# Kernel tuning notes

Hardware: AMD Instinct MI355X
Metric: run time of the kernel (lower is better)

The kernel has to match this reference:

```python
"""Hybrid diffusion / flow-matching backbone: DEPTH layers over latent tokens plus an un-noised context prefix.

Inputs:
  x      (BATCH, SEQ, D_MODEL)     latent tokens on a flattened grid (row = t // GRID_W, col = t % GRID_W)
  c      (BATCH, D_MODEL)          conditioning vector (timestep + pooled condition)
  ctx    (BATCH, CTX_LEN, D_MODEL) context tokens (no grid, no position)
  c_ctx  (D_MODEL,)                learned modulation vector for context tokens
  plus per-layer parameters.
Even layers: multi-head latent attention (A) and differential attention (B) as parallel head groups
(one combined input projection, concatenated heads, one output projection).
Odd layers: grouped-query attention with QK-norm and 2-D axial rotary (C).
Every layer: PEER product-key single-neuron expert FFN.
Each sub-layer: pre-RMSNorm, adaLN shift/scale, gated residual.
Output: latent stream (BATCH, SEQ, D_MODEL).
"""
import math
import jax, jax.numpy as jnp
from jax import lax
import numpy as np

D_MODEL = 2048
BATCH = 2
SEQ = 8192
DEPTH = 4

GRID_W = 64
CTX_LEN = 256
Q_BLOCK = 128
ROPE_BASE = 10000.0
EPS = 1e-6
N_EVEN = (DEPTH + 1) // 2
N_ODD = DEPTH // 2

A_HEADS = 8
A_Q_LORA = 768
A_KV_LORA = 512
A_NOPE = 128
A_ROPE = 64
A_V = 128
A_QK = A_NOPE + A_ROPE

B_HEADS = 8
B_DIM = 64
B_V = 2 * B_DIM

AB_SIZES = (A_Q_LORA, A_KV_LORA, A_ROPE, B_HEADS * 2 * B_DIM, B_HEADS * 2 * B_DIM, B_HEADS * B_V)
AB_IN = sum(AB_SIZES)
AB_OUT = A_HEADS * A_V + B_HEADS * B_V

C_HEADS = 16
C_KV_HEADS = 4
C_GROUP = C_HEADS // C_KV_HEADS
C_DIM = 128
C_IN = (C_HEADS + 2 * C_KV_HEADS) * C_DIM
C_OUT = C_HEADS * C_DIM

P_HEADS = 8
N_KEYS = 128
N_EXPERTS = N_KEYS * N_KEYS
P_DQ = 256
P_TOPK = 16
P_CHUNK = 128


def rmsnorm(x, g):
    xf = x.astype(jnp.float32)
    y = xf * lax.rsqrt(jnp.mean(xf * xf, axis=-1, keepdims=True) + EPS)
    return (y * g.astype(jnp.float32)).astype(x.dtype)


def modulate(h, shift, scale):
    return h * (1 + scale) + shift


def axial_angles(rows, rot_dim):
    n_freq = rot_dim // 4
    freqs = ROPE_BASE ** (-jnp.arange(n_freq, dtype=jnp.float32) / n_freq)
    row = jnp.broadcast_to(jnp.arange(rows, dtype=jnp.float32)[:, None], (rows, GRID_W)).reshape(-1)
    col = jnp.broadcast_to(jnp.arange(GRID_W, dtype=jnp.float32)[None, :], (rows, GRID_W)).reshape(-1)
    return row[:, None] * freqs, col[:, None] * freqs


def rope_half(x, ang):
    half = x.shape[-1] // 2
    a = ang.reshape((ang.shape[0],) + (1,) * (x.ndim - 3) + (ang.shape[-1],))
    cos = jnp.cos(a).astype(x.dtype)
    sin = jnp.sin(a).astype(x.dtype)
    x1, x2 = x[..., :half], x[..., half:]
    return jnp.concatenate([x1 * cos - x2 * sin, x1 * sin + x2 * cos], axis=-1)


def axial_rope(x, ang):
    row_ang, col_ang = ang
    half = x.shape[-1] // 2
    return jnp.concatenate([rope_half(x[..., :half], row_ang), rope_half(x[..., half:], col_ang)], axis=-1)


def sweep_query_blocks(fn, q):
    b, s = q.shape[:2]
    nb = s // Q_BLOCK
    blocks = jnp.moveaxis(q.reshape((b, nb, Q_BLOCK) + q.shape[2:]), 1, 0)
    out = lax.map(fn, blocks)
    return jnp.moveaxis(out, 0, 1).reshape((b, s) + out.shape[3:])


def attend(q, k, v, scale):
    s = jnp.einsum('bqhgd,bkhd->bhgqk', q, k).astype(jnp.float32) * scale
    p = jax.nn.softmax(s, axis=-1).astype(v.dtype)
    return jnp.einsum('bhgqk,bkhd->bqhgd', p, v)


def diff_attend(q, k, v, lam, scale):
    s = jnp.einsum('bqhmd,bkhmd->bhmqk', q, k).astype(jnp.float32) * scale
    p = jax.nn.softmax(s, axis=-1)
    w = (p[:, :, 0] - lam * p[:, :, 1]).astype(v.dtype)
    return jnp.einsum('bhqk,bkhd->bqhd', w, v)


def mixer_ab(h, hz, w_in, g_cq, w_uq, g_ckv, w_ukv, g_qn_a, g_kn_a, lam_vec, g_qn_b, g_kn_b, g_sub,
             w_out, ang_a, ang_b, lam_init, ctx_out):
    split_at = [int(i) for i in np.cumsum(AB_SIZES)[:-1]]

    def project(u):
        bsz, n = u.shape[:2]
        c_q, c_kv, k_rope, bq, bk, bv = jnp.split(u @ w_in, split_at, axis=-1)
        qa = rmsnorm((rmsnorm(c_q, g_cq) @ w_uq).reshape(bsz, n, A_HEADS, A_QK), g_qn_a)
        kv = (rmsnorm(c_kv, g_ckv) @ w_ukv).reshape(bsz, n, A_HEADS, A_NOPE + A_V)
        k_rope = jnp.broadcast_to(k_rope[:, :, None, :], (bsz, n, A_HEADS, A_ROPE))
        ka = rmsnorm(jnp.concatenate([kv[..., :A_NOPE], k_rope], axis=-1), g_kn_a)
        va = kv[..., A_NOPE:]
        qb = rmsnorm(bq.reshape(bsz, n, B_HEADS, 2, B_DIM), g_qn_b)
        kb = rmsnorm(bk.reshape(bsz, n, B_HEADS, 2, B_DIM), g_kn_b)
        vb = bv.reshape(bsz, n, B_HEADS, B_V)
        return qa, ka, va, qb, kb, vb

    def rope_mla(t):
        return jnp.concatenate([t[..., :A_NOPE], axial_rope(t[..., A_NOPE:], ang_a)], axis=-1)

    qa, ka, va, qb, kb, vb = project(h)
    qaz, kaz, vaz, qbz, kbz, vbz = project(hz)
    qa, ka = rope_mla(qa), rope_mla(ka)
    qb, kb = axial_rope(qb, ang_b), axial_rope(kb, ang_b)
    ka_all = jnp.concatenate([ka, kaz], axis=1)
    va_all = jnp.concatenate([va, vaz], axis=1)
    kb_all = jnp.concatenate([kb, kbz], axis=1)
    vb_all = jnp.concatenate([vb, vbz], axis=1)
    lv = lam_vec.astype(jnp.float32)
    lam = jnp.exp(jnp.sum(lv[0] * lv[1])) - jnp.exp(jnp.sum(lv[2] * lv[3])) + lam_init
    sa = A_QK ** -0.5
    sb = B_DIM ** -0.5

    def merge(oa, ob):
        bsz, n = oa.shape[:2]
        ob = rmsnorm(ob, g_sub) * (1.0 - lam_init)
        return jnp.concatenate([oa.reshape(bsz, n, -1), ob.reshape(bsz, n, -1)], axis=-1) @ w_out

    oa = sweep_query_blocks(lambda q: attend(q[:, :, :, None], ka_all, va_all, sa)[:, :, :, 0], qa)
    ob = sweep_query_blocks(lambda q: diff_attend(q, kb_all, vb_all, lam, sb), qb)
    out_x = merge(oa, ob)
    out_z = None
    if ctx_out:
        out_z = merge(attend(qaz[:, :, :, None], kaz, vaz, sa)[:, :, :, 0],
                      diff_attend(qbz, kbz, vbz, lam, sb))
    return out_x, out_z


def mixer_c(h, hz, w_in, g_qn, g_kn, w_out, ang, ctx_out):
    def project(u):
        bsz, n = u.shape[:2]
        p = u @ w_in
        q = p[..., :C_HEADS * C_DIM].reshape(bsz, n, C_KV_HEADS, C_GROUP, C_DIM)
        k = p[..., C_HEADS * C_DIM:(C_HEADS + C_KV_HEADS) * C_DIM].reshape(bsz, n, C_KV_HEADS, C_DIM)
        v = p[..., (C_HEADS + C_KV_HEADS) * C_DIM:].reshape(bsz, n, C_KV_HEADS, C_DIM)
        return rmsnorm(q, g_qn), rmsnorm(k, g_kn), v

    q, k, v = project(h)
    qz, kz, vz = project(hz)
    q, k = axial_rope(q, ang), axial_rope(k, ang)
    k_all = jnp.concatenate([k, kz], axis=1)
    v_all = jnp.concatenate([v, vz], axis=1)
    scale = C_DIM ** -0.5
    bsz, n = h.shape[:2]
    o = sweep_query_blocks(lambda qb: attend(qb, k_all, v_all, scale), q)
    out_x = o.reshape(bsz, n, C_OUT) @ w_out
    out_z = None
    if ctx_out:
        out_z = attend(qz, kz, vz, scale).reshape(bsz, hz.shape[1], C_OUT) @ w_out
    return out_x, out_z


def peer(h, w_pq, sub_keys, expert_u, expert_v):
    bsz, n, d = h.shape
    tokens = h.reshape(-1, P_CHUNK, d)

    def chunk(hc):
        q = (hc @ w_pq).reshape(P_CHUNK, P_HEADS, 2, P_DQ // 2)
        s = jnp.einsum('chpd,hpnd->chpn', q, sub_keys).astype(jnp.float32)
        s_top, i_top = lax.top_k(s, P_TOPK)
        cand = (s_top[:, :, 0, :, None] + s_top[:, :, 1, None, :]).reshape(P_CHUNK, P_HEADS, P_TOPK * P_TOPK)
        cand_idx = (i_top[:, :, 0, :, None] * N_KEYS + i_top[:, :, 1, None, :]).reshape(P_CHUNK, P_HEADS, P_TOPK * P_TOPK)
        best, pos = lax.top_k(cand, P_TOPK)
        idx = jnp.take_along_axis(cand_idx, pos, axis=-1)
        g = jax.nn.softmax(best, axis=-1)
        u = jnp.take(expert_u, idx, axis=0)
        a = jnp.einsum('cd,chkd->chk', hc, u).astype(jnp.float32)
        w = (g * jax.nn.gelu(a)).astype(h.dtype)
        vsel = jnp.take(expert_v, idx, axis=0)
        return jnp.einsum('chk,chkd->cd', w, vsel)

    return lax.map(chunk, tokens).reshape(bsz, n, d)


def setup_inputs(seed: int = 0) -> dict:
    key = jax.random.key(seed)
    ks = iter(jax.random.split(key, 40))
    f32 = jnp.float32

    def nrm(shape, scale):
        return jax.random.normal(next(ks), shape, f32) * scale

    def gain(shape):
        return 1.0 + 0.02 * jax.random.normal(next(ks), shape, f32)

    D = D_MODEL
    return {
        "x": nrm((BATCH, SEQ, D), 1.0),
        "c": nrm((BATCH, D), 1.0),
        "ctx": nrm((BATCH, CTX_LEN, D), 1.0),
        "c_ctx": nrm((D,), 1.0),
        "w_mod": nrm((DEPTH, D, 6 * D), 0.5 * D ** -0.5),
        "b_mod": nrm((DEPTH, 6 * D), 0.02),
        "g_norm1": gain((DEPTH, D)),
        "g_norm2": gain((DEPTH, D)),
        "w_in_ab": nrm((N_EVEN, D, AB_IN), D ** -0.5),
        "g_cq": gain((N_EVEN, A_Q_LORA)),
        "w_uq": nrm((N_EVEN, A_Q_LORA, A_HEADS * A_QK), A_Q_LORA ** -0.5),
        "g_ckv": gain((N_EVEN, A_KV_LORA)),
        "w_ukv": nrm((N_EVEN, A_KV_LORA, A_HEADS * (A_NOPE + A_V)), A_KV_LORA ** -0.5),
        "g_qn_a": gain((N_EVEN, A_QK)),
        "g_kn_a": gain((N_EVEN, A_QK)),
        "lam_vec": nrm((N_EVEN, 4, B_DIM), 0.1),
        "g_qn_b": gain((N_EVEN, B_DIM)),
        "g_kn_b": gain((N_EVEN, B_DIM)),
        "g_sub_b": gain((N_EVEN, B_V)),
        "w_out_ab": nrm((N_EVEN, AB_OUT, D), AB_OUT ** -0.5),
        "w_in_c": nrm((N_ODD, D, C_IN), D ** -0.5),
        "g_qn_c": gain((N_ODD, C_DIM)),
        "g_kn_c": gain((N_ODD, C_DIM)),
        "w_out_c": nrm((N_ODD, C_OUT, D), C_OUT ** -0.5),
        "w_pq": nrm((DEPTH, D, P_HEADS * P_DQ), D ** -0.5),
        "sub_keys": nrm((DEPTH, P_HEADS, 2, N_KEYS, P_DQ // 2), (P_DQ // 2) ** -0.5),
        "expert_u": nrm((DEPTH, N_EXPERTS, D), D ** -0.5),
        "expert_v": nrm((DEPTH, N_EXPERTS, D), (P_HEADS * P_TOPK) ** -0.5),
    }


def reference(x, c, ctx, c_ctx, w_mod, b_mod, g_norm1, g_norm2, w_in_ab, g_cq, w_uq, g_ckv, w_ukv,
              g_qn_a, g_kn_a, lam_vec, g_qn_b, g_kn_b, g_sub_b, w_out_ab, w_in_c, g_qn_c, g_kn_c,
              w_out_c, w_pq, sub_keys, expert_u, expert_v):
    seq = x.shape[1]
    rows = seq // GRID_W
    ang_a = axial_angles(rows, A_ROPE)
    ang_b = axial_angles(rows, B_DIM)
    ang_c = axial_angles(rows, C_DIM)
    z = ctx
    sc = jax.nn.silu(c)
    sz = jax.nn.silu(c_ctx)
    for layer in range(DEPTH):
        last = layer == DEPTH - 1
        e = layer // 2
        mod_x = (sc @ w_mod[layer] + b_mod[layer])[:, None, :]
        mod_z = sz @ w_mod[layer] + b_mod[layer]
        sh1, sc1, gt1, sh2, sc2, gt2 = jnp.split(mod_x, 6, axis=-1)
        zsh1, zsc1, zgt1, zsh2, zsc2, zgt2 = jnp.split(mod_z, 6, axis=-1)

        h = modulate(rmsnorm(x, g_norm1[layer]), sh1, sc1)
        hz = modulate(rmsnorm(z, g_norm1[layer]), zsh1, zsc1)
        if layer % 2 == 0:
            lam_init = 0.8 - 0.6 * math.exp(-0.3 * layer)
            out_x, out_z = mixer_ab(h, hz, w_in_ab[e], g_cq[e], w_uq[e], g_ckv[e], w_ukv[e],
                                    g_qn_a[e], g_kn_a[e], lam_vec[e], g_qn_b[e], g_kn_b[e],
                                    g_sub_b[e], w_out_ab[e], ang_a, ang_b, lam_init, not last)
        else:
            out_x, out_z = mixer_c(h, hz, w_in_c[e], g_qn_c[e], g_kn_c[e], w_out_c[e], ang_c, not last)
        x = x + gt1 * out_x
        x = x + gt2 * peer(modulate(rmsnorm(x, g_norm2[layer]), sh2, sc2),
                           w_pq[layer], sub_keys[layer], expert_u[layer], expert_v[layer])
        if not last:
            z = z + zgt1 * out_z
            z = z + zgt2 * peer(modulate(rmsnorm(z, g_norm2[layer]), zsh2, zsc2),
                                w_pq[layer], sub_keys[layer], expert_u[layer], expert_v[layer])
    return x
```

## Files before the change

kernel.hip:

```cpp
#include <hip/hip_runtime.h>
#include <stdint.h>
#include <stdio.h>

#ifndef MK_PER_PHASE_LAUNCH
#define MK_PER_PHASE_LAUNCH 0
#endif

#ifndef MLA_QL
#define MLA_QL 0
#endif
#ifndef GQA_QL
#define GQA_QL 0
#endif
#ifndef QKT_GRP
#define QKT_GRP 12
#endif
#ifndef MLA_SD
#define MLA_SD 1
#endif
#ifndef GQA_SD
#define GQA_SD 2
#endif
#ifndef ATT_SEL
#define ATT_SEL 3
#endif
#ifndef PH_DOUBLE
#define PH_DOUBLE 0u
#endif
#ifndef PH_MASK
#define PH_MASK 0xFFFFFFFFu
#endif
#define LAS __attribute__((address_space(3)))
typedef unsigned short bf16_t;
typedef short bf16x8 __attribute__((ext_vector_type(8)));
typedef short s16x4 __attribute__((ext_vector_type(4)));
typedef float f32x4 __attribute__((ext_vector_type(4)));
typedef float f32x2 __attribute__((ext_vector_type(2)));
typedef float f32x16 __attribute__((ext_vector_type(16)));
typedef unsigned u32x4 __attribute__((ext_vector_type(4)));
typedef unsigned u32x2 __attribute__((ext_vector_type(2)));
typedef __bf16 bf16x2_t __attribute__((ext_vector_type(2)));

constexpr int DM = 2048, NB = 2, SEQ = 8192, DEPTH = 4, CTXL = 256;
constexpr int TL = NB * SEQ;
constexpr int TZ = NB * CTXL;
constexpr int TT = TL + TZ;
constexpr int KPB = SEQ + CTXL;
constexpr int AB_IN = 4416, AB_INP = 4608;
constexpr int C_IN = 3072;
constexpr int NEXP = 16384;
constexpr float EPS = 1e-6f;
constexpr float LOG2E = 1.4426950408889634f;

constexpr size_t al256(size_t x) { return (x + 255) / 256 * 256; }
constexpr size_t WS_CTL = 0, CTL_BYTES = 1u << 20;
constexpr size_t WS_MOD = WS_CTL + CTL_BYTES;
constexpr size_t WS_TAB16 = WS_MOD + al256((size_t)4 * 3 * 12288 * 4);
constexpr size_t WS_TAB32 = WS_TAB16 + al256((size_t)128 * 16 * 2 * 4);
constexpr size_t WS_LAM = WS_TAB32 + al256((size_t)128 * 32 * 2 * 4);
constexpr size_t WS_WINAB = WS_LAM + 256;
constexpr size_t WS_WUQ = WS_WINAB + (size_t)2 * AB_INP * DM * 2;
constexpr size_t WS_WUKV = WS_WUQ + (size_t)2 * 1536 * 768 * 2;
constexpr size_t WS_WOUTAB = WS_WUKV + (size_t)2 * 2048 * 512 * 2;
constexpr size_t WS_WINC = WS_WOUTAB + (size_t)2 * DM * DM * 2;
constexpr size_t WS_WOUTC = WS_WINC + (size_t)2 * C_IN * DM * 2;
constexpr size_t WS_WPQ = WS_WOUTC + (size_t)2 * DM * DM * 2;
constexpr size_t WS_SUBK = WS_WPQ + (size_t)4 * DM * DM * 2;
constexpr size_t WS_EU = WS_SUBK + (size_t)4 * 8 * 2 * 128 * 128 * 2;
constexpr size_t WS_EV = WS_EU + (size_t)4 * NEXP * DM;
constexpr size_t WS_SU = WS_EV + (size_t)4 * NEXP * DM;
constexpr size_t WS_SV = WS_SU + (size_t)4 * NEXP * 4;
constexpr size_t WS_X = WS_SV + (size_t)4 * NEXP * 4;
constexpr size_t WS_H = WS_X + (size_t)TT * DM * 4;
constexpr size_t WS_P1 = WS_H + (size_t)TT * DM * 2;
constexpr size_t WS_QA = WS_P1 + (size_t)TT * AB_INP * 2;
constexpr size_t WS_KV = WS_QA + (size_t)TT * 1536 * 2;
constexpr size_t WS_Q1 = WS_KV + (size_t)TT * 2048 * 2;
constexpr size_t WS_K1 = WS_Q1 + (size_t)TT * 2048 * 2;
constexpr size_t WS_V1 = WS_K1 + (size_t)TT * 1536 * 2;
constexpr size_t WS_Q2 = WS_V1 + (size_t)TT * 1024 * 2;
constexpr size_t WS_K2 = WS_Q2 + (size_t)TT * 1024 * 2;
constexpr size_t WS_V2 = WS_K2 + (size_t)TT * 1024 * 2;
constexpr size_t WS_OF = WS_V2 + (size_t)TT * 1024 * 2;
constexpr size_t WS_AO = WS_OF + (size_t)TT * 3072 * 4;
constexpr size_t WS_PQ = WS_AO + (size_t)TT * DM * 2;
constexpr size_t WS_PIDX = WS_PQ + (size_t)TT * DM * 2;
constexpr size_t WS_PG = WS_PIDX + (size_t)TT * 128 * 4;
constexpr size_t WS_END = WS_PG + (size_t)TT * 128 * 4;

constexpr int LDS_MAIN = 157696;
constexpr int LDS_MISC = LDS_MAIN;
constexpr int LDS_BYTES = LDS_MAIN + 4096;

__device__ __forceinline__ unsigned cvt_pk_bf16(float lo, float hi) { unsigned r; asm("v_cvt_pk_bf16_f32 %0, %1, %2" : "=v"(r) : "v"(lo), "v"(hi)); return r; }
__device__ __forceinline__ float bf_lo(unsigned w) { return __uint_as_float(w << 16); }
__device__ __forceinline__ float bf_hi(unsigned w) { return __uint_as_float(w & 0xffff0000u); }
template <int M> __device__ __forceinline__ float swz_xor(float v) { return __int_as_float(__builtin_amdgcn_ds_swizzle(__float_as_int(v), (M << 10) | 0x1f)); }
__device__ __forceinline__ float xor32_partner(float v, int lane) {
    const auto rr = __builtin_amdgcn_permlane32_swap(__float_as_uint(v), __float_as_uint(v), false, false);
    return __uint_as_float(lane < 32 ? rr[1] : rr[0]);
}
__device__ __forceinline__ float hw_sum(float v) {
    v += swz_xor<16>(v); v += swz_xor<8>(v); v += swz_xor<4>(v); v += swz_xor<2>(v); v += swz_xor<1>(v);
    return v;
}
__device__ __forceinline__ float wave_sum(float v) {
    v = hw_sum(v);
    const auto rr = __builtin_amdgcn_permlane32_swap(__float_as_uint(v), __float_as_uint(v), false, false);
    return __uint_as_float(rr[0]) + __uint_as_float(rr[1]);
}
__device__ __forceinline__ float wave_max(float v) {
    v = fmaxf(v, swz_xor<16>(v)); v = fmaxf(v, swz_xor<8>(v)); v = fmaxf(v, swz_xor<4>(v)); v = fmaxf(v, swz_xor<2>(v)); v = fmaxf(v, swz_xor<1>(v));
    const auto rr = __builtin_amdgcn_permlane32_swap(__float_as_uint(v), __float_as_uint(v), false, false);
    return fmaxf(__uint_as_float(rr[0]), __uint_as_float(rr[1]));
}
__device__ __forceinline__ int mbcnt64(unsigned long long m) { return (int)__builtin_amdgcn_mbcnt_hi((unsigned)(m >> 32), __builtin_amdgcn_mbcnt_lo((unsigned)m, 0u)); }
__device__ __forceinline__ int fresh_lane() { int l; asm volatile("v_mbcnt_lo_u32_b32 %0, -1, 0\n\tv_mbcnt_hi_u32_b32 %0, -1, %0" : "=v"(l)); return l; }
__device__ __forceinline__ int krow_of(int t) { return t < TL ? (t >> 13) * KPB + (t & (SEQ - 1)) : ((t - TL) >> 8) * KPB + SEQ + ((t - TL) & (CTXL - 1)); }
__device__ __forceinline__ int vsel_of_row(int t) { return t < SEQ ? 0 : (t < TL ? 1 : 2); }

#define XB_TMO      128
#define XB_XCNT(j)  (256  + 64 * (j))
#define XB_XSUB(j)  (1280 + 64 * (j))
#define XB_XGEN(j)  (2304 + 64 * (j))
#define XB_TOP      3328
#define XB_TOPGEN   3392
#define XCD_BAR_WORDS 3456
#define XB_SPIN_CAP (1u << 27)
__device__ __forceinline__ unsigned xb_ld(unsigned* p)              { return __hip_atomic_load(p, __ATOMIC_RELAXED, __HIP_MEMORY_SCOPE_AGENT); }
__device__ __forceinline__ unsigned xb_add(unsigned* p, unsigned v) { return __hip_atomic_fetch_add(p, v, __ATOMIC_RELAXED, __HIP_MEMORY_SCOPE_AGENT); }
__device__ __forceinline__ unsigned xb_xcc_id() { return (unsigned)__builtin_amdgcn_s_getreg((3 << 11) | 20) & 0xFu; }
#define XB_SPIN(cond, bar) do { unsigned _sp = 0; while (cond) { __builtin_amdgcn_s_sleep(1); \
    if ((++_sp & 255u) == 0u) { if (xb_ld(&(bar)[XB_TMO])) break; if (_sp > XB_SPIN_CAP) { atomicAdd(&(bar)[XB_TMO], 1u); break; } } } } while (0)
struct XcdBarrier { unsigned* bar; unsigned x; volatile LAS unsigned* st; };
__device__ __forceinline__ XcdBarrier xcd_barrier_post(unsigned* bar, volatile LAS unsigned* st) {
    XcdBarrier b; b.bar = bar; b.x = xb_xcc_id(); b.st = st;
    if (threadIdx.x == 0) (void)xb_add(&bar[XB_XCNT(b.x)], 1u);
    return b;
}
__device__ __forceinline__ void xcd_barrier_complete(unsigned* bar, unsigned x, unsigned& nloc, unsigned& nx) {
    asm volatile("" : "+s"(x));
    const unsigned G = gridDim.x * gridDim.y * gridDim.z;
    unsigned sum, cnt, mine, sp = 0u;
    for (;;) {
        sum = 0u; cnt = 0u; mine = 0u;
#pragma unroll
        for (unsigned j = 0; j < 16; ++j) { const unsigned c = xb_ld(&bar[XB_XCNT(j)]); sum += c; cnt += (c > 0u) ? 1u : 0u; mine = (j == x) ? c : mine; }
        if (sum == G) break;
        __builtin_amdgcn_s_sleep(1);
        if ((++sp & 255u) == 0u) { if (xb_ld(&bar[XB_TMO])) break; if (sp > XB_SPIN_CAP) { atomicAdd(&bar[XB_TMO], 1u); break; } }
    }
    nloc = mine > 0u ? mine : 1u; nx = cnt > 0u ? cnt : 1u;
}
__device__ __forceinline__ void xcd_barrier(const XcdBarrier& b, const bool thread0  ) {
    asm volatile("s_waitcnt vmcnt(0)" ::: "memory");
    __syncthreads();
    if (thread0) {
        unsigned* bar = b.bar;
        __builtin_amdgcn_s_waitcnt(0);
        unsigned nloc = b.st[0], nx = b.st[1];
        if (nloc == 0u) { xcd_barrier_complete(bar, b.x, nloc, nx); b.st[0] = nloc; b.st[1] = nx; }
        const unsigned old = xb_add(&bar[XB_XSUB(b.x)], 1u);
        const unsigned gen = old / nloc;
        if (old + 1u == (gen + 1u) * nloc) {
            __builtin_amdgcn_fence(__ATOMIC_RELEASE, "agent");
            asm volatile("s_waitcnt vmcnt(0)" ::: "memory");
            const unsigned og = xb_add(&bar[XB_TOP], 1u);
            const unsigned tg = og / nx;
            if (og + 1u == (tg + 1u) * nx) xb_add(&bar[XB_TOPGEN], 1u);
            else XB_SPIN(xb_ld(&bar[XB_TOPGEN]) == tg, bar);
            __builtin_amdgcn_fence(__ATOMIC_ACQUIRE, "agent");
            xb_add(&bar[XB_XGEN(b.x)], 1u);
            asm volatile("s_waitcnt vmcnt(0)" ::: "memory");
        } else {
            XB_SPIN(xb_ld(&bar[XB_XGEN(b.x)]) == gen, bar);
            __builtin_amdgcn_fence(__ATOMIC_ACQUIRE, "agent");
            asm volatile("s_waitcnt vmcnt(0)" ::: "memory");
        }
    }
    __syncthreads();
}

namespace pg8 {
constexpr int BM = 256, BK = 64, HALF = 128, HTB = HALF * BK * 2, STAGE_BYTES = 8 * HTB, NXCD = 8, WGM = 8;
__host__ __device__ __forceinline__ int lds_byte(int r, int c) { const int st = (r >> 4) * 2 + (c >> 5), rr = r & 15, cc = c & 31, ob = rr * 64 + cc * 2; return st * 1024 + (ob ^ (((ob >> 9) & 1) << 5)); }
__host__ __device__ __forceinline__ void stage_rc(int b, int& R, int& C) { const int st = b / 1024, sb = b % 1024, swz = sb ^ (((sb >> 9) & 1) << 5); R = (st >> 1) * 16 + swz / 64; C = (st & 1) * 32 + (swz % 64) / 2; }
__host__ __device__ __forceinline__ int perm32(int rho) { const int n = rho >> 4, i = rho & 15; return 8 * (i >> 2) + 4 * n + (i & 3); }
struct Unit { int pm, pn; };
struct Gemm { const bf16_t* A; const bf16_t* Bt; int M, N, K, lda; };
struct StaticOrder {
    int nM, nN, nwg, G, c;
    __host__ __device__ void init(int M, int N, int G_, int c_) { nM = M / BM; nN = N / BM; nwg = nM * nN; G = G_; c = c_; }
    __host__ __device__ bool next(int i, Unit& u) const {
        const long L = (long)i * G + c; if (L >= nwg) return false;
        int wgid = (int)L; { const int q = nwg / NXCD, r = nwg % NXCD, xcd = wgid % NXCD, off = wgid / NXCD; wgid = (xcd < r ? xcd * (q + 1) : r * (q + 1) + (xcd - r) * q) + off; }
        const int nig = WGM * nN, gid = wgid / nig, fm = gid * WGM, gsz = (nM - fm) < WGM ? (nM - fm) : WGM;
        u.pm = fm + ((wgid % nig) % gsz); u.pn = (wgid % nig) / gsz; return true;
    }
    __device__ __forceinline__ void a_ready(const Unit&) const {}
    __device__ __forceinline__ void done(const Unit&) const {}
};
struct EpiBf16 {
    static constexpr bool PERM = true;
    bf16_t* O; int ldc;
    __device__ __forceinline__ void operator()(const f32x4 (&acc)[2][2][4][2], const Unit& u, int wr, int wc, int fr, int fq) const {
        const int row0 = u.pm * BM + wr * 64 + fr; const int col0 = u.pn * BM + wc * 32 + 8 * fq;
#pragma unroll
        for (int ai = 0; ai < 2; ++ai)
#pragma unroll
            for (int m = 0; m < 4; ++m) { bf16_t* rowp = O + (size_t)(row0 + ai * HALF + m * 16) * ldc + col0;
#pragma unroll
                for (int bj = 0; bj < 2; ++bj) { const f32x4 v0 = acc[ai][bj][m][0], v1 = acc[ai][bj][m][1];
                    u32x4 w; w.x = cvt_pk_bf16(v0[0], v0[1]); w.y = cvt_pk_bf16(v0[2], v0[3]); w.z = cvt_pk_bf16(v1[0], v1[1]); w.w = cvt_pk_bf16(v1[2], v1[3]);
                    *(u32x4*)(rowp + bj * HALF) = w; } }
    }
};
struct EpiResid {
    static constexpr bool PERM = false;
    float* X; const float* modl; int chunk;
    __device__ __forceinline__ void operator()(const f32x4 (&acc)[2][2][4][2], const Unit& u, int wr, int wc, int fr, int fq) const {
        const int row0 = u.pm * BM + wr * 64 + fr, col0 = u.pn * BM + wc * 32 + 4 * fq;
        const int vs = u.pm < 32 ? 0 : (u.pm < 64 ? 1 : 2);
        const float* gate = modl + (size_t)vs * 12288 + chunk * 2048 + col0;
        f32x4 gv[2][2];
#pragma unroll
        for (int bj = 0; bj < 2; ++bj)
#pragma unroll
            for (int n = 0; n < 2; ++n) gv[bj][n] = *(const f32x4*)(gate + bj * HALF + n * 16);
#pragma unroll
        for (int ai = 0; ai < 2; ++ai)
#pragma unroll
            for (int m = 0; m < 4; ++m) { float* rowp = X + (size_t)(row0 + ai * HALF + m * 16) * DM + col0;
#pragma unroll
                for (int bj = 0; bj < 2; ++bj)
#pragma unroll
                    for (int n = 0; n < 2; ++n) { float* p = rowp + bj * HALF + n * 16; const f32x4 xo = *(const f32x4*)p; *(f32x4*)p = xo + gv[bj][n] * acc[ai][bj][m][n]; } }
    }
};

template <class Epi, class Sched>
__device__ __forceinline__ void gemm_phase(LAS unsigned char* lds, const Gemm g, const Sched& S, const Epi& E, int tid_in) {
    const int tid_l = tid_in * 64 + fresh_lane();
    const int tid = tid_l, wid = tid_in  , lane = tid & 63, wr = wid >> 2, wc = wid & 3, fr = lane & 15, fq = lane >> 4;
    const int K = g.K, nt = K / BK, lda = g.lda;
    unsigned voffA[2], voffB[2];
#pragma unroll
    for (int i = 0; i < 2; ++i) { int R, C; stage_rc(tid * 16 + i * 8192, R, C); const int Rb = Epi::PERM ? ((R & ~31) + perm32(R & 31)) : R;
        voffA[i] = (unsigned)(R * lda + C) * 2u; voffB[i] = (unsigned)(Rb * K + C) * 2u; }
    const size_t kstep = (size_t)(BK * 2);
    const size_t hstepA = (size_t)HALF * lda * 2, hstepB = (size_t)HALF * K * 2;
    const size_t tstepA = 2 * hstepA, tstepB = 2 * hstepB;
    const unsigned ldsw = (unsigned)wid * 1024u;
    const int aoff = lds_byte(wr * 64 + fr, fq * 8), boff = lds_byte(wc * 32 + fr, fq * 8);
#define PG8_SA(b, h) (((b) * 2 + (h)) * HTB)
#define PG8_SB(b, h) ((4 + (b) * 2 + (h)) * HTB)
#define PG8_STAGE(bufoff, gbase, voff) do { _Pragma("unroll") for (int _i = 0; _i < 2; ++_i) \
        __builtin_amdgcn_global_load_lds((const unsigned*)((const char*)(gbase) + (voff)[_i]), (LAS unsigned*)(lds + (bufoff) + ldsw + _i * 8192), 16, 0, 0); } while (0)
#define PG8_LDA(dst, b, h) do { _Pragma("unroll") for (int m = 0; m < 4; ++m) _Pragma("unroll") for (int k = 0; k < 2; ++k) dst[m][k] = *(const LAS bf16x8*)(lds + PG8_SA(b, h) + aoff + m * 2048 + k * 1024); } while (0)
#define PG8_LDB(dst, b, h) do { _Pragma("unroll") for (int n = 0; n < 2; ++n) _Pragma("unroll") for (int k = 0; k < 2; ++k) dst[n][k] = *(const LAS bf16x8*)(lds + PG8_SB(b, h) + boff + n * 2048 + k * 1024); } while (0)
#define PG8_MMA(ai, bj, At, Bt) do { __builtin_amdgcn_s_setprio(1); _Pragma("unroll") for (int m = 0; m < 4; ++m) _Pragma("unroll") for (int n = 0; n < 2; ++n) _Pragma("unroll") for (int k = 0; k < 2; ++k) \
        acc[ai][bj][m][n] = __builtin_amdgcn_mfma_f32_16x16x32_bf16(Bt[n][k], At[m][k], acc[ai][bj][m][n], 0, 0, 0); __builtin_amdgcn_s_setprio(0); } while (0)
#define PG8_WAIT_V(n) asm volatile("s_waitcnt vmcnt(" #n ")" ::: "memory")
#define PG8_WAIT_L(n) asm volatile("s_waitcnt lgkmcnt(" #n ")" ::: "memory")
#define PG8_BAR __builtin_amdgcn_s_barrier()
#define PG8_SCHED __builtin_amdgcn_sched_barrier(0)
    Unit cur, nxt; int ui = 0;
    if (!S.next(0, cur)) return;
    f32x4 acc[2][2][4][2];
#pragma unroll
    for (int a = 0; a < 2; ++a)
#pragma unroll
        for (int b = 0; b < 2; ++b)
#pragma unroll
            for (int m = 0; m < 4; ++m)
#pragma unroll
                for (int n = 0; n < 2; ++n) acc[a][b][m][n] = (f32x4){0.f, 0.f, 0.f, 0.f};
    bf16x8 At[4][2], B0[2][2], B1[2][2];
    const char* cA = (const char*)g.A + (size_t)cur.pm * tstepA; const char* cB = (const char*)g.Bt + (size_t)cur.pn * tstepB;
    S.a_ready(cur);
    PG8_STAGE(PG8_SB(0, 0), cB, voffB); PG8_STAGE(PG8_SA(0, 0), cA, voffA); PG8_STAGE(PG8_SB(0, 1), cB + hstepB, voffB); PG8_STAGE(PG8_SA(0, 1), cA + hstepA, voffA);
    if (wr == 1) PG8_BAR;
    PG8_WAIT_V(4); PG8_BAR;
    PG8_STAGE(PG8_SB(1, 0), cB + kstep, voffB); PG8_STAGE(PG8_SA(1, 0), cA + kstep, voffA); PG8_STAGE(PG8_SB(1, 1), cB + hstepB + kstep, voffB);
    PG8_WAIT_V(6); PG8_BAR;
    for (;;) {
        const bool has_next = S.next(ui + 1, nxt);
        const char* nA = has_next ? (const char*)g.A + (size_t)nxt.pm * tstepA : cA; const char* nB = has_next ? (const char*)g.Bt + (size_t)nxt.pn * tstepB : cB;
        for (int t = 0; t < nt; t += 2) {
            const bool last = (t == nt - 2);
            const char* a1 = cA + (size_t)(t + 1) * kstep;
            const char* a2 = last ? nA : cA + (size_t)(t + 2) * kstep; const char* b2 = last ? nB : cB + (size_t)(t + 2) * kstep;
            const char* a3 = a2 + kstep; const char* b3 = b2 + kstep;
            if (last && has_next) S.a_ready(nxt);
            PG8_LDB(B0, 0, 0); PG8_SCHED; PG8_LDA(At, 0, 0); PG8_STAGE(PG8_SA(1, 1), a1 + hstepA, voffA);
            PG8_WAIT_L(8); PG8_BAR; PG8_WAIT_L(0); PG8_MMA(0, 0, At, B0); PG8_BAR; PG8_SCHED;
            PG8_LDB(B1, 0, 1); PG8_STAGE(PG8_SB(0, 0), b2, voffB);
            PG8_BAR; PG8_WAIT_L(0); PG8_MMA(0, 1, At, B1); PG8_BAR;
            PG8_LDA(At, 0, 1); PG8_STAGE(PG8_SA(0, 0), a2, voffA);
            PG8_BAR; PG8_WAIT_L(0); PG8_MMA(1, 0, At, B0); PG8_BAR; PG8_SCHED;
            PG8_STAGE(PG8_SB(0, 1), b2 + hstepB, voffB);
            PG8_WAIT_V(6); PG8_BAR; PG8_MMA(1, 1, At, B1); PG8_BAR;
            PG8_LDB(B0, 1, 0); PG8_SCHED; PG8_LDA(At, 1, 0); PG8_STAGE(PG8_SA(0, 1), a2 + hstepA, voffA);
            PG8_WAIT_L(8); PG8_BAR; PG8_WAIT_L(0); PG8_MMA(0, 0, At, B0); PG8_BAR; PG8_SCHED;
            PG8_LDB(B1, 1, 1); PG8_STAGE(PG8_SB(1, 0), b3, voffB);
            PG8_BAR; PG8_WAIT_L(0); PG8_MMA(0, 1, At, B1); PG8_BAR;
            PG8_LDA(At, 1, 1); PG8_STAGE(PG8_SA(1, 0), a3, voffA);
            PG8_BAR; PG8_WAIT_L(0); PG8_MMA(1, 0, At, B0); PG8_BAR; PG8_SCHED;
            PG8_STAGE(PG8_SB(1, 1), b3 + hstepB, voffB);
            PG8_WAIT_V(6); PG8_BAR; PG8_MMA(1, 1, At, B1); PG8_BAR;
        }
        E(acc, cur, wr, wc, fr, fq); S.done(cur);
        if (!has_next) break;
#pragma unroll
        for (int a = 0; a < 2; ++a)
#pragma unroll
            for (int b = 0; b < 2; ++b)
#pragma unroll
                for (int m = 0; m < 4; ++m)
#pragma unroll
                    for (int n = 0; n < 2; ++n) acc[a][b][m][n] = (f32x4){0.f, 0.f, 0.f, 0.f};
        cur = nxt; cA = nA; cB = nB; ++ui;
    }
    PG8_WAIT_V(0);
    if (wr == 0) PG8_BAR;
    PG8_BAR;
#undef PG8_SA
#undef PG8_SB
#undef PG8_STAGE
#undef PG8_LDA
#undef PG8_LDB
#undef PG8_MMA
#undef PG8_WAIT_V
#undef PG8_WAIT_L
#undef PG8_BAR
#undef PG8_SCHED
}
}

namespace att {
constexpr int NW = 8, QBLK = 32, KVBLK = 64, DV = 128;
constexpr float THR = 8.f;
constexpr int SHM_V = KVBLK * DV * 2;
#define SBAR() __builtin_amdgcn_sched_barrier(0)
__device__ __forceinline__ int crow(int r, int hi) { return (r & 3) + 8 * (r >> 2) + 4 * hi; }
__device__ __forceinline__ unsigned cvtpk(float lo, float hi) { unsigned r; asm volatile("v_cvt_pk_bf16_f32 %0, %1, %2" : "=v"(r) : "v"(lo), "v"(hi)); return r; }
__device__ __forceinline__ void partialSM(f32x16& p0, f32x16& p1, float& m_reg, float& mn, float& alpha, const float C, const float thr_raw) {
    float pmax = p0[0];
#pragma unroll
    for (int r = 1; r < 16; ++r) pmax = fmaxf(pmax, p0[r]);
#pragma unroll
    for (int r = 0; r < 16; ++r) pmax = fmaxf(pmax, p1[r]);
    { auto rr = __builtin_amdgcn_permlane32_swap(__float_as_uint(pmax), __float_as_uint(pmax), false, false);
      pmax = fmaxf(__uint_as_float(rr[0]), __uint_as_float(rr[1])); }
    if (__builtin_expect(__all(pmax - m_reg <= thr_raw), 1)) { mn = m_reg; alpha = 1.f; }
    else { mn = fmaxf(m_reg, pmax); alpha = __builtin_amdgcn_exp2f((m_reg - mn) * C); m_reg = mn; }
    const float mnC = -mn * C;
#pragma unroll
    for (int r = 0; r < 16; ++r) p0[r] = fmaf(p0[r], C, mnC);
#pragma unroll
    for (int r = 0; r < 16; ++r) p1[r] = fmaf(p1[r], C, mnC);
#pragma unroll
    for (int r = 0; r < 16; ++r) p0[r] = __builtin_amdgcn_exp2f(p0[r]);
}
__device__ __forceinline__ void finishSM(f32x16& p0, f32x16& p1, float alpha, float& l_reg, bf16x8& pa0, bf16x8& pa1, bf16x8& pa2, bf16x8& pa3) {
#pragma unroll
    for (int r = 0; r < 16; ++r) p1[r] = __builtin_amdgcn_exp2f(p1[r]);
    float ps = 0;
#pragma unroll
    for (int r = 0; r < 16; ++r) ps += p0[r];
#pragma unroll
    for (int r = 0; r < 16; ++r) ps += p1[r];
    { auto rr = __builtin_amdgcn_permlane32_swap(__float_as_uint(ps), __float_as_uint(ps), false, false);
      ps = __uint_as_float(rr[0]) + __uint_as_float(rr[1]); }
    l_reg = l_reg * alpha + ps;
#define PK4(P, BASE, OUT) do { unsigned a0 = cvtpk(P[BASE + 0], P[BASE + 1]), a1 = cvtpk(P[BASE + 2], P[BASE + 3]);   \
    unsigned b0 = cvtpk(P[BASE + 4], P[BASE + 5]), b1 = cvtpk(P[BASE + 6], P[BASE + 7]);                              \
    auto r0 = __builtin_amdgcn_permlane32_swap(a0, b0, false, false); auto r1 = __builtin_amdgcn_permlane32_swap(a1, b1, false, false); \
    u32x4 w = {r0[0], r1[0], r0[1], r1[1]}; OUT = *reinterpret_cast<bf16x8*>(&w); } while (0)
    PK4(p0, 0, pa0); PK4(p0, 8, pa1); PK4(p1, 0, pa2); PK4(p1, 8, pa3);
#undef PK4
}
template <int DQK, int QL>
__device__ __forceinline__ void qkt(f32x16& p0, f32x16& p1, const char* Ks, const bf16x8 (&qr)[DQK / 16 - QL], const char* qpark, int r32, int hi) {
    constexpr int RS = DQK * 2 + 16, NQR = DQK / 16 - QL, GRP = (DQK > 128) ? QKT_GRP : DQK / 16;
    p0 = f32x16{}; p1 = f32x16{};
#pragma unroll
    for (int g0 = 0; g0 < DQK / 16; g0 += GRP) {
#pragma unroll
        for (int d0 = g0; d0 < g0 + GRP; ++d0) { const int cb = (d0 * 16 + hi * 8) * 2;
            const bf16x8 b0 = *reinterpret_cast<const bf16x8*>(Ks + r32 * RS + cb);
            const bf16x8 b1 = *reinterpret_cast<const bf16x8*>(Ks + (32 + r32) * RS + cb);
            bf16x8 qf; if (d0 < NQR) qf = qr[d0 < NQR ? d0 : 0]; else qf = *reinterpret_cast<const bf16x8*>(qpark + (d0 - NQR) * 1024);
            p0 = __builtin_amdgcn_mfma_f32_32x32x16_bf16(b0, qf, p0, 0, 0, 0);
            p1 = __builtin_amdgcn_mfma_f32_32x32x16_bf16(b1, qf, p1, 0, 0, 0); }
        if (g0 + GRP < DQK / 16) SBAR();
    }
}
__device__ __forceinline__ int v_st(int k, int c) { const int kk = (k & ~0xC) | ((k & 4) << 1) | ((k & 8) >> 1); return ((kk >> 3) * 4 + (c >> 5)) * 512 + ((kk & 7) * 32 + (c & 31)) * 2; }
__device__ __forceinline__ int v_rd_base(int lane) { return ((lane & 3) << 3) | (((lane >> 2) & 3) << 6) | (((lane >> 4) & 1) << 5) | (((lane >> 5) & 1) << 8); }
constexpr int v_rd_off(int d0, int ks, int half) { return d0 * 512 + ks * 4096 + half * 2048; }
template <int OFF> __device__ __forceinline__ s16x4 tr_read(int vb) {
    s16x4 r; asm volatile("ds_read_b64_tr_b16 %0, %1 offset:%2" : "=&v"(r) : "v"(vb), "i"(OFF) : "memory"); return r;
}
template <int D0> __device__ __forceinline__ void pv_one(f32x16& od, int vb, bf16x8 pa0, bf16x8 pa1, bf16x8 pa2, bf16x8 pa3) {
    const s16x4 l0 = tr_read<v_rd_off(D0, 0, 0)>(vb), h0 = tr_read<v_rd_off(D0, 0, 1)>(vb), l1 = tr_read<v_rd_off(D0, 1, 0)>(vb), h1 = tr_read<v_rd_off(D0, 1, 1)>(vb);
    const s16x4 l2 = tr_read<v_rd_off(D0, 2, 0)>(vb), h2 = tr_read<v_rd_off(D0, 2, 1)>(vb), l3 = tr_read<v_rd_off(D0, 3, 0)>(vb), h3 = tr_read<v_rd_off(D0, 3, 1)>(vb);
    asm volatile("s_waitcnt lgkmcnt(0)" ::: "memory"); SBAR();
#define PK(L, H) (bf16x8){L[0], L[1], L[2], L[3], H[0], H[1], H[2], H[3]}
    od = __builtin_amdgcn_mfma_f32_32x32x16_bf16(pa0, PK(l0, h0), od, 0, 0, 0);
    od = __builtin_amdgcn_mfma_f32_32x32x16_bf16(pa1, PK(l1, h1), od, 0, 0, 0);
    od = __builtin_amdgcn_mfma_f32_32x32x16_bf16(pa2, PK(l2, h2), od, 0, 0, 0);
    od = __builtin_amdgcn_mfma_f32_32x32x16_bf16(pa3, PK(l3, h3), od, 0, 0, 0);
#undef PK
}
__device__ __forceinline__ void pv_d0(f32x16* o, int vb, bf16x8 pa0, bf16x8 pa1, bf16x8 pa2, bf16x8 pa3) {
    pv_one<0>(o[0], vb, pa0, pa1, pa2, pa3); pv_one<1>(o[1], vb, pa0, pa1, pa2, pa3); pv_one<2>(o[2], vb, pa0, pa1, pa2, pa3); pv_one<3>(o[3], vb, pa0, pa1, pa2, pa3);
}
template <int DQK> struct ScaleOf { static constexpr float scale = DQK == 192 ? 0.07216878364870322f : (DQK == 128 ? 0.08838834764831845f : 0.125f); };
template <int DQK, int SDEPTH, int QL, int ldq, int ldk, int ldv, int ldo>
__device__ __forceinline__ void attn_body(const bf16_t* __restrict__ Qb, const bf16_t* __restrict__ Kh, const bf16_t* __restrict__ Vh,
                                          float* __restrict__ Ob, int seq, char* lds, int tid_in) {
    constexpr float C = ScaleOf<DQK>::scale * 1.4426950408889634f, thr_raw = THR / ScaleOf<DQK>::scale;
    constexpr int RS = DQK * 2 + 16  , SHM_K = KVBLK * RS, NKP = DQK / 64, KPR = DQK / 8;
    const int tid_l = tid_in * 64 + fresh_lane();
    const int tid = tid_l, wid = tid_in  , lane = tid & 63, r32 = lane & 31, hi = lane >> 5;
    char* V_lds = lds; char* K_lds = lds + 2 * SHM_V;
    float* ws = (float*)(lds + 2 * SHM_V + 2 * SHM_K) + wid * 64; float* li_l = ws; float* al_l = ws + 32;
    constexpr int NQR = DQK / 16 - QL;
    char* qpark = lds + 2 * SHM_V + 2 * SHM_K + 2048 + wid * (QL * 1024) + lane * 16;
    float m_reg = -1e30f, l_reg = 0; f32x16 o[4] = {}; bf16x8 qr[NQR];
    const bf16_t* Qw = Qb + (size_t)(wid * QBLK + r32) * ldq + hi * 8;
#pragma unroll
    for (int d0 = 0; d0 < NQR; ++d0) qr[d0] = *reinterpret_cast<const bf16x8*>(Qw + d0 * 16);
#pragma unroll
    for (int d0 = 0; d0 < QL; ++d0) *(bf16x8*)(qpark + d0 * 1024) = *reinterpret_cast<const bf16x8*>(Qw + (NQR + d0) * 16);
    const int sr = tid >> 4, sc = (tid & 15) * 8, vst0 = v_st(sr, sc), vst1 = v_st(32 + sr, sc);
    int koff[NKP], klds[NKP];
#pragma unroll
    for (int i = 0; i < NKP; ++i) { const int row = tid >> 3, c8 = (tid & 7) + 8 * i; koff[i] = row * ldk + c8 * 8; klds[i] = row * RS + c8 * 16; }
    const int vb0 = (int)(uintptr_t)V_lds + v_rd_base(lane);
    bf16x8 sv0[SDEPTH], sv1[SDEPTH], sk[SDEPTH][NKP];
#define SLOAD(i, k0) do { sv0[i] = *reinterpret_cast<const bf16x8*>(&Vh[(size_t)((k0) + sr) * ldv + sc]); sv1[i] = *reinterpret_cast<const bf16x8*>(&Vh[(size_t)((k0) + 32 + sr) * ldv + sc]); \
    _Pragma("unroll") for (int _q = 0; _q < NKP; ++_q) sk[i][_q] = *reinterpret_cast<const bf16x8*>(&Kh[(size_t)(k0) * ldk + koff[_q]]); } while (0)
#define SWRITE(b, i) do { *(bf16x8*)(V_lds + (b) * SHM_V + vst0) = sv0[i]; *(bf16x8*)(V_lds + (b) * SHM_V + vst1) = sv1[i]; \
    _Pragma("unroll") for (int _q = 0; _q < NKP; ++_q) *(bf16x8*)(K_lds + (b) * SHM_K + klds[_q]) = sk[i][_q]; } while (0)
#define SWAIT() do { if constexpr (SDEPTH == 2) { if constexpr (NKP == 1) asm volatile("s_waitcnt vmcnt(3)" ::: "memory"); else if constexpr (NKP == 2) asm volatile("s_waitcnt vmcnt(4)" ::: "memory"); else asm volatile("s_waitcnt vmcnt(5)" ::: "memory"); } \
    else asm volatile("s_waitcnt vmcnt(0)" ::: "memory"); } while (0)
#define RESC(a) do { if (__any((a) < 1.f)) { if (hi == 0) al_l[r32] = (a); asm volatile("s_waitcnt lgkmcnt(0)" ::: "memory"); \
    _Pragma("unroll") for (int d = 0; d < 4; ++d) _Pragma("unroll") for (int r = 0; r < 16; ++r) o[d][r] *= al_l[crow(r, hi)]; } } while (0)
    f32x16 pA0, pA1, pB0, pB1; float mnA, mnB, alA, alB; bf16x8 pa0, pa1, pa2, pa3; const int NT = seq / KVBLK;
    constexpr int SE = 0, SO = SDEPTH - 1;
    SLOAD(SE, 0); asm volatile("s_waitcnt vmcnt(0)" ::: "memory"); SWRITE(0, SE); __syncthreads();
    qkt<DQK, QL>(pA0, pA1, K_lds, qr, qpark, r32, hi); partialSM(pA0, pA1, m_reg, mnA, alA, C, thr_raw);
    SLOAD(SO, KVBLK); if constexpr (SDEPTH == 2) { if (2 < NT) SLOAD(SE, 2 * KVBLK); }
    SWAIT(); SWRITE(1, SO); __syncthreads();
    for (int j = 1; j + 1 < NT; j += 2) {
        SBAR(); qkt<DQK, QL>(pB0, pB1, K_lds + SHM_K, qr, qpark, r32, hi);
        finishSM(pA0, pA1, alA, l_reg, pa0, pa1, pa2, pa3); SBAR();
        SLOAD(SO, (j + SDEPTH) * KVBLK); SBAR();
        pv_d0(o, vb0, pa0, pa1, pa2, pa3); partialSM(pB0, pB1, m_reg, mnB, alB, C, thr_raw);
        __syncthreads(); SWAIT(); SWRITE(0, SE);
        RESC(alB); __syncthreads();
        SBAR(); qkt<DQK, QL>(pA0, pA1, K_lds, qr, qpark, r32, hi);
        finishSM(pB0, pB1, alB, l_reg, pa0, pa1, pa2, pa3); SBAR();
        if (SDEPTH == 1 || j + 3 < NT) SLOAD(SE, (j + 1 + SDEPTH) * KVBLK); SBAR();
        pv_d0(o, vb0 + SHM_V, pa0, pa1, pa2, pa3); partialSM(pA0, pA1, m_reg, mnA, alA, C, thr_raw);
        __syncthreads(); SWAIT(); SWRITE(1, SO);
        RESC(alA); __syncthreads();
    }
    SBAR(); qkt<DQK, QL>(pB0, pB1, K_lds + SHM_K, qr, qpark, r32, hi);
    finishSM(pA0, pA1, alA, l_reg, pa0, pa1, pa2, pa3); SBAR();
    pv_d0(o, vb0, pa0, pa1, pa2, pa3); partialSM(pB0, pB1, m_reg, mnB, alB, C, thr_raw);
    __syncthreads(); RESC(alB);
    finishSM(pB0, pB1, alB, l_reg, pa0, pa1, pa2, pa3); SBAR();
    pv_d0(o, vb0 + SHM_V, pa0, pa1, pa2, pa3);
    if (hi == 0) li_l[r32] = l_reg; asm volatile("s_waitcnt lgkmcnt(0)" ::: "memory");
    float rli[16];
#pragma unroll
    for (int r = 0; r < 16; ++r) rli[r] = __builtin_amdgcn_rcpf(li_l[crow(r, hi)]);
    float* Ow = Ob + (size_t)(wid * QBLK) * ldo;
#pragma unroll
    for (int r = 0; r < 16; ++r) { const int orow = crow(r, hi);
#pragma unroll
        for (int d0 = 0; d0 < 4; ++d0) Ow[(size_t)orow * ldo + d0 * 32 + r32] = o[d0][r] * rli[r]; }
    __syncthreads();
#undef SLOAD
#undef SWRITE
#undef SWAIT
#undef RESC
}
template <int DQK, int QL, int ldq, int ldk, int ldv, int ldo>
__device__ __forceinline__ void attn_body_simple(const bf16_t* __restrict__ Qb, const bf16_t* __restrict__ Kh, const bf16_t* __restrict__ Vh,
                                                 float* __restrict__ Ob, int seq, char* lds, int tid_in) {
    constexpr float C = ScaleOf<DQK>::scale * 1.4426950408889634f, thr_raw = THR / ScaleOf<DQK>::scale;
    constexpr int RS = DQK * 2 + 16  , SHM_K = KVBLK * RS, NKP = DQK / 64, KPR = DQK / 8;
    const int tid_l = tid_in * 64 + fresh_lane();
    const int tid = tid_l, wid = tid_in  , lane = tid & 63, r32 = lane & 31, hi = lane >> 5;
    char* V_lds = lds; char* K_lds = lds + 2 * SHM_V;
    float* ws = (float*)(lds + 2 * SHM_V + 2 * SHM_K) + wid * 64; float* li_l = ws; float* al_l = ws + 32;
    constexpr int NQR = DQK / 16 - QL;
    char* qpark = lds + 2 * SHM_V + 2 * SHM_K + 2048 + wid * (QL * 1024) + lane * 16;
    float m_reg = -1e30f, l_reg = 0; f32x16 o[4] = {}; bf16x8 qr[NQR];
    const bf16_t* Qw = Qb + (size_t)(wid * QBLK + r32) * ldq + hi * 8;
#pragma unroll
    for (int d0 = 0; d0 < NQR; ++d0) qr[d0] = *reinterpret_cast<const bf16x8*>(Qw + d0 * 16);
#pragma unroll
    for (int d0 = 0; d0 < QL; ++d0) *(bf16x8*)(qpark + d0 * 1024) = *reinterpret_cast<const bf16x8*>(Qw + (NQR + d0) * 16);
    const int sr = tid >> 4, sc = (tid & 15) * 8, vst0 = v_st(sr, sc), vst1 = v_st(32 + sr, sc);
    int koff[NKP], klds[NKP];
#pragma unroll
    for (int i = 0; i < NKP; ++i) { const int row = tid >> 3, c8 = (tid & 7) + 8 * i; koff[i] = row * ldk + c8 * 8; klds[i] = row * RS + c8 * 16; }
    const int vb0 = (int)(uintptr_t)V_lds + v_rd_base(lane);
    bf16x8 sv0, sv1, sk[NKP];
#define SLOAD(k0) do { sv0 = *reinterpret_cast<const bf16x8*>(&Vh[(size_t)((k0) + sr) * ldv + sc]); sv1 = *reinterpret_cast<const bf16x8*>(&Vh[(size_t)((k0) + 32 + sr) * ldv + sc]); \
    _Pragma("unroll") for (int _q = 0; _q < NKP; ++_q) sk[_q] = *reinterpret_cast<const bf16x8*>(&Kh[(size_t)(k0) * ldk + koff[_q]]); } while (0)
#define SWRITE(b) do { *(bf16x8*)(V_lds + (b) * SHM_V + vst0) = sv0; *(bf16x8*)(V_lds + (b) * SHM_V + vst1) = sv1; \
    _Pragma("unroll") for (int _q = 0; _q < NKP; ++_q) *(bf16x8*)(K_lds + (b) * SHM_K + klds[_q]) = sk[_q]; } while (0)
#define RESC(a) do { if (__any((a) < 1.f)) { if (hi == 0) al_l[r32] = (a); asm volatile("s_waitcnt lgkmcnt(0)" ::: "memory"); \
    _Pragma("unroll") for (int d = 0; d < 4; ++d) _Pragma("unroll") for (int r = 0; r < 16; ++r) o[d][r] *= al_l[crow(r, hi)]; } } while (0)
    const int NT = seq / KVBLK;
    SLOAD(0); asm volatile("s_waitcnt vmcnt(0)" ::: "memory"); SWRITE(0); __syncthreads();
    for (int j = 0; j < NT; ++j) {
        const int b = j & 1;
        if (j + 1 < NT) SLOAD((j + 1) * KVBLK);
        SBAR();
        f32x16 p0, p1; float mn, al; bf16x8 pa0, pa1, pa2, pa3;
        { const char* Ks = K_lds + b * SHM_K; p0 = f32x16{}; p1 = f32x16{};
#pragma unroll
          for (int d0 = 0; d0 < DQK / 16; ++d0) { const int cb = (d0 * 16 + hi * 8) * 2;
              const bf16x8 b0 = *reinterpret_cast<const bf16x8*>(Ks + r32 * RS + cb);
              const bf16x8 b1 = *reinterpret_cast<const bf16x8*>(Ks + (32 + r32) * RS + cb);
              bf16x8 qf; if (d0 < NQR) qf = qr[d0 < NQR ? d0 : 0]; else qf = *(const bf16x8*)(qpark + (d0 - NQR) * 1024);
              p0 = __builtin_amdgcn_mfma_f32_32x32x16_bf16(b0, qf, p0, 0, 0, 0);
              p1 = __builtin_amdgcn_mfma_f32_32x32x16_bf16(b1, qf, p1, 0, 0, 0); } }
        partialSM(p0, p1, m_reg, mn, al, C, thr_raw);
        RESC(al);
        finishSM(p0, p1, al, l_reg, pa0, pa1, pa2, pa3); SBAR();
        pv_d0(o, vb0 + b * SHM_V, pa0, pa1, pa2, pa3);
        if (j + 1 < NT) { asm volatile("s_waitcnt vmcnt(0)" ::: "memory"); SWRITE(b ^ 1); }
        __syncthreads();
    }
    if (hi == 0) li_l[r32] = l_reg; asm volatile("s_waitcnt lgkmcnt(0)" ::: "memory");
    float rli[16];
#pragma unroll
    for (int r = 0; r < 16; ++r) rli[r] = __builtin_amdgcn_rcpf(li_l[crow(r, hi)]);
    float* Ow = Ob + (size_t)(wid * QBLK) * ldo;
#pragma unroll
    for (int r = 0; r < 16; ++r) { const int orow = crow(r, hi);
#pragma unroll
        for (int d0 = 0; d0 < 4; ++d0) Ow[(size_t)orow * ldo + d0 * 32 + r32] = o[d0][r] * rli[r]; }
    __syncthreads();
#undef SLOAD
#undef SWRITE
#undef RESC
}
}

struct Params {
    const float* x; const float* c; const float* ctx; const float* c_ctx; const float* w_mod; const float* b_mod; const float* g_norm1; const float* g_norm2;
    const float* w_in_ab; const float* g_cq; const float* w_uq; const float* g_ckv; const float* w_ukv; const float* g_qn_a; const float* g_kn_a; const float* lam_vec;
    const float* g_qn_b; const float* g_kn_b; const float* g_sub_b; const float* w_out_ab; const float* w_in_c; const float* g_qn_c; const float* g_kn_c; const float* w_out_c;
    const float* w_pq; const float* sub_keys; const float* expert_u; const float* expert_v;
    float* out; unsigned char* ws; int ph_lo, ph_hi;
};

typedef const __attribute__((address_space(4))) Params CParams;
struct Ctx {
    int tid, lane, wid, G, vcu, bx;
    unsigned char* ws; char* lds;
};

__device__ __forceinline__ void tconv(const Ctx& F, const float* src, bf16_t* dst, const float* gain, int nmat, int K, int N, int Npad) {
    float* tile = (float*)(F.lds + 32768);
    const int ntn = Npad / 64, ntk = K / 64, per = ntn * ntk, total = per * nmat;
    for (int it = F.vcu; it < total; it += F.G) {
        const int mat = it / per, rem = it % per, tn = rem / ntk, tk = rem % ntk, k0 = tk * 64, n0 = tn * 64;
        const float* s = src + (size_t)mat * K * N; bf16_t* d = dst + (size_t)mat * Npad * K;
        __syncthreads();
        { const int r = F.tid >> 4, c4 = (F.tid & 15) * 4;
#pragma unroll
          for (int i = 0; i < 2; ++i) { const int rr = r + i * 32; f32x4 v = (f32x4){0.f, 0.f, 0.f, 0.f};
              if (n0 + c4 < N) v = *(const f32x4*)(s + (size_t)(k0 + rr) * N + n0 + c4);
              tile[rr * 65 + c4 + 0] = v[0]; tile[rr * 65 + c4 + 1] = v[1]; tile[rr * 65 + c4 + 2] = v[2]; tile[rr * 65 + c4 + 3] = v[3]; } }
        __syncthreads();
        { const int n = F.tid >> 3, kc = (F.tid & 7) * 8; float v[8];
#pragma unroll
          for (int e = 0; e < 8; ++e) { v[e] = tile[(kc + e) * 65 + n]; if (gain) v[e] *= gain[(size_t)mat * K + k0 + kc + e]; }
          u32x4 w; w.x = cvt_pk_bf16(v[0], v[1]); w.y = cvt_pk_bf16(v[2], v[3]); w.z = cvt_pk_bf16(v[4], v[5]); w.w = cvt_pk_bf16(v[6], v[7]);
          *(u32x4*)(d + (size_t)(n0 + n) * K + k0 + kc) = w; }
    }
}
__device__ __forceinline__ void cvt_flat(const Ctx& F, const float* src, bf16_t* dst, size_t n8) {
    for (size_t i = (size_t)F.vcu * 512 + F.tid; i < n8; i += (size_t)F.G * 512) {
        const f32x4 a = *(const f32x4*)(src + i * 8), b = *(const f32x4*)(src + i * 8 + 4);
        u32x4 w; w.x = cvt_pk_bf16(a[0], a[1]); w.y = cvt_pk_bf16(a[2], a[3]); w.z = cvt_pk_bf16(b[0], b[1]); w.w = cvt_pk_bf16(b[2], b[3]);
        *(u32x4*)(dst + i * 8) = w;
    }
}
__device__ __forceinline__ void cvt_rows_fp8(const Ctx& F, const float* src, unsigned char* dst, float* descale, int R) {
    for (int row = F.vcu * 8 + F.wid; row < R; row += F.G * 8) {
        const float* s = src + (size_t)row * DM; f32x4 v[8]; float am = 0.f;
#pragma unroll
        for (int j = 0; j < 2; ++j)
#pragma unroll
            for (int i = 0; i < 4; ++i) { v[j * 4 + i] = *(const f32x4*)(s + j * 1024 + F.lane * 16 + i * 4);
#pragma unroll
                for (int e = 0; e < 4; ++e) am = fmaxf(am, fabsf(v[j * 4 + i][e])); }
        am = wave_max(am);
        const float sc = am > 0.f ? 384.f / am : 1.f;
#pragma unroll
        for (int j = 0; j < 2; ++j) { u32x4 w;
#pragma unroll
            for (int i = 0; i < 4; ++i) { const f32x4 x = v[j * 4 + i] * sc; unsigned p = __builtin_amdgcn_cvt_pk_fp8_f32(x[0], x[1], 0u, false); p = __builtin_amdgcn_cvt_pk_fp8_f32(x[2], x[3], p, true); w[i] = p; }
            *(u32x4*)(dst + (size_t)row * DM + j * 1024 + F.lane * 16) = w; }
        if (F.lane == 0) descale[row] = am > 0.f ? am * (1.f / 384.f) : 1.f;
    }
}
__device__ __forceinline__ float silu_f(float v) { return v / (1.f + __expf(-v)); }

__device__ __forceinline__ void prologue_phase(const Ctx& F, CParams& P) {
    unsigned char* ws = F.ws;
    {
        float* sv = (float*)F.lds;
        float* part = (float*)(F.lds + 24576);
        for (int i = F.tid; i < 3 * DM; i += 512) { const int v = i / DM, k = i % DM; const float cv = v < 2 ? P.c[v * DM + k] : P.c_ctx[k]; sv[i] = silu_f(cv); }
        __syncthreads();
        float* mod = (float*)(ws + WS_MOD);
        for (int it = F.vcu; it < DEPTH * 192; it += F.G) {
            const int l = it / 192, n0 = (it % 192) * 64;
            const float* wp = P.w_mod + ((size_t)l * DM + F.wid * 256) * 12288 + n0 + F.lane;
            float a0 = 0.f, a1 = 0.f, a2 = 0.f;
#pragma unroll 8
            for (int k = 0; k < 256; ++k) { const float w = wp[(size_t)k * 12288]; const int kk = F.wid * 256 + k; a0 += sv[kk] * w; a1 += sv[DM + kk] * w; a2 += sv[2 * DM + kk] * w; }
            part[(F.wid * 3 + 0) * 64 + F.lane] = a0; part[(F.wid * 3 + 1) * 64 + F.lane] = a1; part[(F.wid * 3 + 2) * 64 + F.lane] = a2;
            __syncthreads();
            if (F.wid < 3) { float s = 0.f;
#pragma unroll
                for (int w = 0; w < 8; ++w) s += part[(w * 3 + F.wid) * 64 + F.lane];
                mod[((size_t)l * 3 + F.wid) * 12288 + n0 + F.lane] = s + P.b_mod[(size_t)l * 12288 + n0 + F.lane]; }
            __syncthreads();
        }
    }
    if (F.vcu == 0) {
        float* t16 = (float*)(ws + WS_TAB16); float* t32 = (float*)(ws + WS_TAB32);
        for (int i = F.tid; i < 128 * 16; i += 512) { const int pos = i >> 4, f = i & 15; const float fr = powf(10000.f, -(float)f / 16.f); const float a = (float)pos * fr; float s, c; sincosf(a, &s, &c); t16[i * 2] = c; t16[i * 2 + 1] = s; }
        for (int i = F.tid; i < 128 * 32; i += 512) { const int pos = i >> 5, f = i & 31; const float fr = powf(10000.f, -(float)f / 32.f); const float a = (float)pos * fr; float s, c; sincosf(a, &s, &c); t32[i * 2] = c; t32[i * 2 + 1] = s; }
        if (F.wid < 2) { const float* lv = P.lam_vec + F.wid * 256; const float d1 = wave_sum(lv[F.lane] * lv[64 + F.lane]), d2 = wave_sum(lv[128 + F.lane] * lv[192 + F.lane]);
            const float lam_init = 0.8f - 0.6f * expf(-0.3f * (float)(2 * F.wid));
            if (F.lane == 0) ((float*)(ws + WS_LAM))[F.wid] = expf(d1) - expf(d2) + lam_init; }
    }
    tconv(F, P.w_in_ab, (bf16_t*)(ws + WS_WINAB), nullptr, 2, DM, AB_IN, AB_INP);
    tconv(F, P.w_uq, (bf16_t*)(ws + WS_WUQ), P.g_cq, 2, 768, 1536, 1536);
    tconv(F, P.w_ukv, (bf16_t*)(ws + WS_WUKV), P.g_ckv, 2, 512, 2048, 2048);
    tconv(F, P.w_out_ab, (bf16_t*)(ws + WS_WOUTAB), nullptr, 2, DM, DM, DM);
    tconv(F, P.w_in_c, (bf16_t*)(ws + WS_WINC), nullptr, 2, DM, C_IN, C_IN);
    tconv(F, P.w_out_c, (bf16_t*)(ws + WS_WOUTC), nullptr, 2, DM, DM, DM);
    tconv(F, P.w_pq, (bf16_t*)(ws + WS_WPQ), nullptr, 4, DM, DM, DM);
    cvt_flat(F, P.sub_keys, (bf16_t*)(ws + WS_SUBK), (size_t)4 * 8 * 2 * 128 * 128 / 8);
    cvt_rows_fp8(F, P.expert_u, ws + WS_EU, (float*)(ws + WS_SU), 4 * NEXP);
    cvt_rows_fp8(F, P.expert_v, ws + WS_EV, (float*)(ws + WS_SV), 4 * NEXP);
}

__device__ __forceinline__ void norm_phase(const Ctx& F, CParams& P, int layer, int which  , int m_rows) {
    float* X = (float*)(F.ws + WS_X); bf16_t* H = (bf16_t*)(F.ws + WS_H);
    const float* mod = (const float*)(F.ws + WS_MOD) + (size_t)layer * 3 * 12288;
    const float* gn = (which ? P.g_norm2 : P.g_norm1) + (size_t)layer * DM;
    const bool from_in = (layer == 0 && which == 0);
    for (int t = F.vcu * 8 + F.wid; t < m_rows; t += F.G * 8) {
        const int vs = vsel_of_row(t);
        const float* src = from_in ? (t < TL ? P.x + (size_t)t * DM : P.ctx + (size_t)(t - TL) * DM) : X + (size_t)t * DM;
        const float* shf = mod + (size_t)vs * 12288 + (which ? 3 : 0) * DM; const float* scl = shf + DM;
        f32x4 v[8]; float ss = 0.f;
#pragma unroll
        for (int j = 0; j < 8; ++j) { v[j] = *(const f32x4*)(src + j * 256 + F.lane * 4); ss += v[j][0] * v[j][0] + v[j][1] * v[j][1] + v[j][2] * v[j][2] + v[j][3] * v[j][3]; }
        ss = wave_sum(ss);
        const float rstd = rsqrtf(ss * (1.f / DM) + EPS);
#pragma unroll
        for (int j = 0; j < 8; ++j) { const int c = j * 256 + F.lane * 4;
            if (from_in) *(f32x4*)(X + (size_t)t * DM + c) = v[j];
            const f32x4 g = *(const f32x4*)(gn + c), sc = *(const f32x4*)(scl + c), sh = *(const f32x4*)(shf + c);
            f32x4 y;
#pragma unroll
            for (int e = 0; e < 4; ++e) y[e] = (v[j][e] * rstd * g[e]) * (1.f + sc[e]) + sh[e];
            u32x2 w; w.x = cvt_pk_bf16(y[0], y[1]); w.y = cvt_pk_bf16(y[2], y[3]);
            *(u32x2*)(H + (size_t)t * DM + c) = w; }
    }
}

__device__ __forceinline__ void rope16(float& x0, float& x1, int l2, int row, int col, const float* t16) {
    const int o = 2 * l2, seg = o >> 5, i = o & 31, f = i & 15, pos = seg ? col : row; const bool first = i < 16;
    const float p0 = swz_xor<8>(x0), p1 = swz_xor<8>(x1);
    const f32x4 cs = *(const f32x4*)(t16 + (pos * 16 + f) * 2);
    if (first) { x0 = x0 * cs[0] - p0 * cs[1]; x1 = x1 * cs[2] - p1 * cs[3]; }
    else       { x0 = p0 * cs[1] + x0 * cs[0]; x1 = p1 * cs[3] + x1 * cs[2]; }
}
__device__ __forceinline__ void rope32(float& x0, float& x1, int l2, int pos, const float* t32) {
    const int i = 2 * l2, f = i & 31; const bool first = i < 32;
    const float p0 = swz_xor<16>(x0), p1 = swz_xor<16>(x1);
    const f32x4 cs = *(const f32x4*)(t32 + (pos * 32 + f) * 2);
    if (first) { x0 = x0 * cs[0] - p0 * cs[1]; x1 = x1 * cs[2] - p1 * cs[3]; }
    else       { x0 = p0 * cs[1] + x0 * cs[0]; x1 = p1 * cs[3] + x1 * cs[2]; }
}
__device__ __forceinline__ void ldpair(const bf16_t* p, float& a, float& b) { const unsigned w = *(const unsigned*)p; a = bf_lo(w); b = bf_hi(w); }
__device__ __forceinline__ void stpair(bf16_t* p, float a, float b) { *(unsigned*)p = cvt_pk_bf16(a, b); }

__device__ __forceinline__ void qkv_even_phase(const Ctx& F, CParams& P, int e) {
    const bf16_t* P1 = (const bf16_t*)(F.ws + WS_P1); const bf16_t* QA = (const bf16_t*)(F.ws + WS_QA); const bf16_t* KV = (const bf16_t*)(F.ws + WS_KV);
    bf16_t* Qm = (bf16_t*)(F.ws + WS_Q1); bf16_t* Km = (bf16_t*)(F.ws + WS_K1); bf16_t* Vm = (bf16_t*)(F.ws + WS_V1);
    bf16_t* Qd = (bf16_t*)(F.ws + WS_Q2); bf16_t* Kd = (bf16_t*)(F.ws + WS_K2); bf16_t* Vd = (bf16_t*)(F.ws + WS_V2);
    const float* t16 = (const float*)(F.ws + WS_TAB16);
    const float* gqa = P.g_qn_a + e * 192; const float* gka = P.g_kn_a + e * 192; const float* gqb = P.g_qn_b + e * 64; const float* gkb = P.g_kn_b + e * 64;
    const int l2 = F.lane & 31, hw = F.lane >> 5;
    for (int t = F.vcu * 8 + F.wid; t < TT; t += F.G * 8) {
        const bool latent = t < TL; const int s = t & (SEQ - 1), row = s >> 6, col = s & 63; const int kr = krow_of(t);
        const bf16_t* p1 = P1 + (size_t)t * AB_INP;
        float ss = 0.f;
#pragma unroll
        for (int j = 0; j < 3; ++j) { const u32x2 w = *(const u32x2*)(p1 + j * 256 + F.lane * 4); const float a = bf_lo(w.x), b = bf_hi(w.x), c = bf_lo(w.y), d = bf_hi(w.y); ss += a * a + b * b + c * c + d * d; }
        ss = wave_sum(ss); const float rstd_q = rsqrtf(ss * (1.f / 768.f) + EPS);
        float s2 = 0.f;
        { const u32x4 w = *(const u32x4*)(p1 + 768 + F.lane * 8);
#pragma unroll
          for (int q = 0; q < 4; ++q) { const float a = bf_lo(w[q]), b = bf_hi(w[q]); s2 += a * a + b * b; } }
        s2 = wave_sum(s2); const float rstd_kv = rsqrtf(s2 * (1.f / 512.f) + EPS);
#pragma unroll 1
        for (int it = 0; it < 4; ++it) { const int h = it * 2 + hw; const bf16_t* src = QA + (size_t)t * 1536 + h * 192 + 2 * l2;
            float x[3][2]; float sq = 0.f;
#pragma unroll
            for (int c = 0; c < 3; ++c) { ldpair(src + c * 64, x[c][0], x[c][1]); x[c][0] *= rstd_q; x[c][1] *= rstd_q; sq += x[c][0] * x[c][0] + x[c][1] * x[c][1]; }
            sq = hw_sum(sq); const float r = rsqrtf(sq * (1.f / 192.f) + EPS);
#pragma unroll
            for (int c = 0; c < 3; ++c) { x[c][0] *= r * gqa[c * 64 + 2 * l2]; x[c][1] *= r * gqa[c * 64 + 2 * l2 + 1]; }
            if (latent) rope16(x[2][0], x[2][1], l2, row, col, t16);
            bf16_t* dst = Qm + ((size_t)t * 8 + h) * 192 + 2 * l2;
#pragma unroll
            for (int c = 0; c < 3; ++c) stpair(dst + c * 64, x[c][0], x[c][1]); }
#pragma unroll 1
        for (int it = 0; it < 4; ++it) { const int h = it * 2 + hw; const bf16_t* src = KV + (size_t)t * 2048 + h * 256 + 2 * l2;
            float x[3][2]; float sq = 0.f;
#pragma unroll
            for (int c = 0; c < 2; ++c) { ldpair(src + c * 64, x[c][0], x[c][1]); x[c][0] *= rstd_kv; x[c][1] *= rstd_kv; }
            ldpair(p1 + 1280 + 2 * l2, x[2][0], x[2][1]);
#pragma unroll
            for (int c = 0; c < 3; ++c) sq += x[c][0] * x[c][0] + x[c][1] * x[c][1];
            sq = hw_sum(sq); const float r = rsqrtf(sq * (1.f / 192.f) + EPS);
#pragma unroll
            for (int c = 0; c < 3; ++c) { x[c][0] *= r * gka[c * 64 + 2 * l2]; x[c][1] *= r * gka[c * 64 + 2 * l2 + 1]; }
            if (latent) rope16(x[2][0], x[2][1], l2, row, col, t16);
            bf16_t* dst = Km + ((size_t)kr * 8 + h) * 192 + 2 * l2;
#pragma unroll
            for (int c = 0; c < 3; ++c) stpair(dst + c * 64, x[c][0], x[c][1]);
            bf16_t* dv = Vm + ((size_t)kr * 8 + h) * 128 + 2 * l2;
#pragma unroll
            for (int c = 0; c < 2; ++c) { float a, b; ldpair(src + 128 + c * 64, a, b); stpair(dv + c * 64, a * rstd_kv, b * rstd_kv); } }
#pragma unroll 1
        for (int it = 0; it < 8; ++it) { const int hm = it * 2 + hw;
            float a, b; ldpair(p1 + 1344 + hm * 64 + 2 * l2, a, b);
            float sq = hw_sum(a * a + b * b); float r = rsqrtf(sq * (1.f / 64.f) + EPS);
            a *= r * gqb[2 * l2]; b *= r * gqb[2 * l2 + 1];
            if (latent) rope16(a, b, l2, row, col, t16);
            stpair(Qd + ((size_t)t * 16 + hm) * 64 + 2 * l2, a, b);
            ldpair(p1 + 2368 + hm * 64 + 2 * l2, a, b);
            sq = hw_sum(a * a + b * b); r = rsqrtf(sq * (1.f / 64.f) + EPS);
            a *= r * gkb[2 * l2]; b *= r * gkb[2 * l2 + 1];
            if (latent) rope16(a, b, l2, row, col, t16);
            stpair(Kd + ((size_t)kr * 16 + hm) * 64 + 2 * l2, a, b); }
#pragma unroll
        for (int j = 0; j < 2; ++j) *(u32x4*)(Vd + (size_t)kr * 1024 + j * 512 + F.lane * 8) = *(const u32x4*)(p1 + 3392 + j * 512 + F.lane * 8);
    }
}
__device__ __forceinline__ void qkv_odd_phase(const Ctx& F, CParams& P, int e) {
    const bf16_t* P1 = (const bf16_t*)(F.ws + WS_P1);
    bf16_t* Qc = (bf16_t*)(F.ws + WS_Q1); bf16_t* Kc = (bf16_t*)(F.ws + WS_K1); bf16_t* Vc = (bf16_t*)(F.ws + WS_V1);
    const float* t32 = (const float*)(F.ws + WS_TAB32);
    const float* gq = P.g_qn_c + e * 128; const float* gk = P.g_kn_c + e * 128;
    const int l2 = F.lane & 31, hw = F.lane >> 5;
    for (int t = F.vcu * 8 + F.wid; t < TT; t += F.G * 8) {
        const bool latent = t < TL; const int s = t & (SEQ - 1), row = s >> 6, col = s & 63; const int kr = krow_of(t);
        const bf16_t* p1 = P1 + (size_t)t * C_IN;
#pragma unroll 1
        for (int it = 0; it < 10; ++it) {
            const bool isq = it < 8; const int h = (isq ? it : it - 8) * 2 + hw;
            const bf16_t* src = p1 + (isq ? 0 : 2048) + h * 128 + 2 * l2; const float* g = isq ? gq : gk;
            float x[2][2]; float sq = 0.f;
#pragma unroll
            for (int c = 0; c < 2; ++c) { ldpair(src + c * 64, x[c][0], x[c][1]); sq += x[c][0] * x[c][0] + x[c][1] * x[c][1]; }
            sq = hw_sum(sq); const float r = rsqrtf(sq * (1.f / 128.f) + EPS);
#pragma unroll
            for (int c = 0; c < 2; ++c) { x[c][0] *= r * g[c * 64 + 2 * l2]; x[c][1] *= r * g[c * 64 + 2 * l2 + 1]; }
            if (latent) { rope32(x[0][0], x[0][1], l2, row, t32); rope32(x[1][0], x[1][1], l2, col, t32); }
            bf16_t* dst = isq ? Qc + ((size_t)t * 16 + h) * 128 + 2 * l2 : Kc + ((size_t)kr * 4 + h) * 128 + 2 * l2;
#pragma unroll
            for (int c = 0; c < 2; ++c) stpair(dst + c * 64, x[c][0], x[c][1]); }
        *(u32x4*)(Vc + (size_t)kr * 512 + F.lane * 8) = *(const u32x4*)(p1 + 2560 + F.lane * 8);
    }
}

template <int DQK, int SDEPTH, int ldo, int NH, int NKVH, int NVH>
__device__ __forceinline__ void attn_phase(const Ctx& F, const bf16_t* Qbuf, const bf16_t* Kbuf, const bf16_t* Vbuf, float* OF, int ocol0, bool with_ctx) {
    constexpr int kv_div = NH / NKVH, v_div = NH / NVH;
    const int n_lat = NH * NB * 32, n_tot = n_lat + (with_ctx ? NH * NB : 0);
    constexpr int ldq = NH * DQK, ldk = NKVH * DQK, ldv = NVH * 128;
    for (int u = F.vcu; u < n_tot; u += F.G) {
        int b, h, qrow0, kstart, seq;
        if (u < n_lat) { const int bh = u >> 5, qb = u & 31; b = bh / NH; h = bh % NH; qrow0 = b * SEQ + qb * 256; kstart = b * KPB; seq = KPB; }
        else { const int bh = u - n_lat; b = bh / NH; h = bh % NH; qrow0 = TL + b * CTXL; kstart = b * KPB + SEQ; seq = CTXL; }
        const bf16_t* Qp = Qbuf + ((size_t)qrow0 * NH + h) * DQK;
        const bf16_t* Kp = Kbuf + ((size_t)kstart * NKVH + h / kv_div) * DQK;
        const bf16_t* Vp = Vbuf + ((size_t)kstart * NVH + h / v_div) * 128;
        float* Op = OF + (size_t)qrow0 * ldo + ocol0 + h * 128;
        if constexpr (SDEPTH == 0) att::attn_body_simple<DQK, (DQK == 192 ? MLA_QL : 0), ldq, ldk, ldv, ldo>(Qp, Kp, Vp, Op, seq, F.lds, F.wid);
        else att::attn_body<DQK, SDEPTH, (DQK == 192 ? MLA_QL : (DQK == 128 ? GQA_QL : 0)), ldq, ldk, ldv, ldo>(Qp, Kp, Vp, Op, seq, F.lds, F.wid);
    }
}

__device__ __forceinline__ void merge_even_phase(const Ctx& F, CParams& P, int e, int layer, int m_rows) {
    const float* OF = (const float*)(F.ws + WS_OF); bf16_t* AO = (bf16_t*)(F.ws + WS_AO);
    const float lam = ((const float*)(F.ws + WS_LAM))[e];
    const float lam_init = 0.8f - 0.6f * expf(-0.3f * (float)layer);
    const float* gs = P.g_sub_b + e * 128;
    const int l2 = F.lane & 31, hw = F.lane >> 5;
    for (int t = F.vcu * 8 + F.wid; t < m_rows; t += F.G * 8) {
        const float* of = OF + (size_t)t * 3072; bf16_t* ao = AO + (size_t)t * DM;
#pragma unroll
        for (int j = 0; j < 4; ++j) { const f32x4 v = *(const f32x4*)(of + j * 256 + F.lane * 4); u32x2 w; w.x = cvt_pk_bf16(v[0], v[1]); w.y = cvt_pk_bf16(v[2], v[3]); *(u32x2*)(ao + j * 256 + F.lane * 4) = w; }
#pragma unroll
        for (int it = 0; it < 4; ++it) { const int h = it * 2 + hw;
            const f32x4 o0 = *(const f32x4*)(of + 1024 + (2 * h) * 128 + l2 * 4), o1 = *(const f32x4*)(of + 1024 + (2 * h + 1) * 128 + l2 * 4);
            f32x4 d = o0 - lam * o1;
            float sq = hw_sum(d[0] * d[0] + d[1] * d[1] + d[2] * d[2] + d[3] * d[3]);
            const float r = rsqrtf(sq * (1.f / 128.f) + EPS) * (1.f - lam_init);
            const f32x4 g = *(const f32x4*)(gs + l2 * 4);
            u32x2 w; w.x = cvt_pk_bf16(d[0] * r * g[0], d[1] * r * g[1]); w.y = cvt_pk_bf16(d[2] * r * g[2], d[3] * r * g[3]);
            *(u32x2*)(ao + 1024 + h * 128 + l2 * 4) = w; }
    }
}
__device__ __forceinline__ void merge_odd_phase(const Ctx& F, int m_rows) {
    const float* OF = (const float*)(F.ws + WS_OF); bf16_t* AO = (bf16_t*)(F.ws + WS_AO);
    for (int t = F.vcu * 8 + F.wid; t < m_rows; t += F.G * 8) {
        const float* of = OF + (size_t)t * 2048; bf16_t* ao = AO + (size_t)t * DM;
#pragma unroll
        for (int j = 0; j < 8; ++j) { const f32x4 v = *(const f32x4*)(of + j * 256 + F.lane * 4); u32x2 w; w.x = cvt_pk_bf16(v[0], v[1]); w.y = cvt_pk_bf16(v[2], v[3]); *(u32x2*)(ao + j * 256 + F.lane * 4) = w; }
    }
}

__device__ __forceinline__ void wave_lds_fence() { asm volatile("s_waitcnt lgkmcnt(0)" ::: "memory"); __builtin_amdgcn_wave_barrier(); asm volatile("" ::: "memory"); }
__device__ __forceinline__ unsigned fkey(float f) { const unsigned b = __float_as_uint(f); return b ^ ((unsigned)((int)b >> 31) | 0x80000000u); }
__device__ __forceinline__ float funkey(unsigned k) { return __uint_as_float((k & 0x80000000u) ? (k ^ 0x80000000u) : ~k); }
__device__ __forceinline__ unsigned umed3(unsigned a, unsigned b, unsigned c) { unsigned r; asm("v_med3_u32 %0, %1, %2, %3" : "=v"(r) : "v"(a), "v"(b), "v"(c)); return r; }
__device__ __forceinline__ void kins16(unsigned (&L)[16], unsigned k) {
#pragma unroll
    for (int p = 15; p >= 1; --p) L[p] = umed3(L[p - 1], L[p], k);
    L[0] = L[0] > k ? L[0] : k;
}
__device__ __forceinline__ void scan_set(unsigned (&L)[16], const bf16_t* qbase  , const bf16_t* kbase  , float* buf, int lane) {
    const int r32 = lane & 31, hi = lane >> 5;
#pragma unroll
    for (int p = 0; p < 16; ++p) L[p] = 0u;
    bf16x8 a0[8], a1[8];
    { const bf16_t* ap = qbase + (size_t)r32 * DM + hi * 8;
#pragma unroll
      for (int ks = 0; ks < 8; ++ks) { a0[ks] = *(const bf16x8*)(ap + ks * 16); a1[ks] = *(const bf16x8*)(ap + (size_t)32 * DM + ks * 16); } }
#pragma unroll 1
    for (int kb = 0; kb < 4; ++kb) {
        f32x16 acc0 = {}, acc1 = {};
        { const bf16_t* bp = kbase + (size_t)(kb * 32 + r32) * 128 + hi * 8;
          bf16x8 b[8];
#pragma unroll
          for (int ks = 0; ks < 8; ++ks) b[ks] = *(const bf16x8*)(bp + ks * 16);
#pragma unroll
          for (int ks = 0; ks < 8; ++ks) { acc0 = __builtin_amdgcn_mfma_f32_32x32x16_bf16(a0[ks], b[ks], acc0, 0, 0, 0); acc1 = __builtin_amdgcn_mfma_f32_32x32x16_bf16(a1[ks], b[ks], acc1, 0, 0, 0); } }
        wave_lds_fence();
#pragma unroll
        for (int r = 0; r < 16; ++r) { const int rowi = att::crow(r, hi); buf[rowi * 33 + r32] = acc0[r]; buf[(32 + rowi) * 33 + r32] = acc1[r]; }
        wave_lds_fence();
        const unsigned tb = 127u - (unsigned)(kb * 32);
#pragma unroll 8
        for (int k = 0; k < 32; ++k) kins16(L, (fkey(buf[lane * 33 + k]) & ~127u) | (tb - (unsigned)k));
    }
}
__device__ __forceinline__ void peer_select_phase(const Ctx& F, int layer, int m_rows) {
    const bf16_t* PQ = (const bf16_t*)(F.ws + WS_PQ); const bf16_t* SK = (const bf16_t*)(F.ws + WS_SUBK) + (size_t)layer * 8 * 2 * 128 * 128;
    int* PIDX = (int*)(F.ws + WS_PIDX); float* PG = (float*)(F.ws + WS_PG);
    float* buf = (float*)F.lds + F.wid * (64 * 33);
    const int lane = F.lane;
    const int nunits = (m_rows / 64) * 8;
    for (int u = F.vcu * 8 + F.wid; u < nunits; u += F.G * 8) {
        const int tile = u >> 3, h = u & 7, t0 = tile * 64;
        unsigned Ka[16], Kb[16];
        scan_set(Ka, PQ + (size_t)t0 * DM + h * 256, SK + (size_t)(h * 2) * 128 * 128, buf, lane);
        scan_set(Kb, PQ + (size_t)t0 * DM + h * 256 + 128, SK + (size_t)(h * 2 + 1) * 128 * 128, buf, lane);
        wave_lds_fence();
        float la[16], lb[16];
#pragma unroll
        for (int p = 0; p < 16; ++p) { la[p] = funkey(Ka[p] & ~127u); lb[p] = funkey(Kb[p] & ~127u);
            buf[lane * 33 + p] = __int_as_float(127 - (int)(Ka[p] & 127u)); buf[lane * 33 + 16 + p] = __int_as_float(127 - (int)(Kb[p] & 127u)); }
        wave_lds_fence();
        unsigned Kc[16];
#pragma unroll
        for (int p = 0; p < 16; ++p) Kc[p] = 0u;
#pragma unroll
        for (int r1 = 0; r1 < 16; ++r1)
#pragma unroll
            for (int r2 = 0; r2 < 16; ++r2) if ((r1 + 1) * (r2 + 1) <= 16) kins16(Kc, (fkey(la[r1] + lb[r2]) & ~255u) | (unsigned)(255 - (16 * r1 + r2)));
        float bv[16], sm = 0.f; unsigned idx[16];
#pragma unroll
        for (int p = 0; p < 16; ++p) { const int code = 255 - (int)(Kc[p] & 255u); bv[p] = funkey(Kc[p] & ~255u);
            idx[p] = (unsigned)(__float_as_int(buf[lane * 33 + (code >> 4)]) * 128 + __float_as_int(buf[lane * 33 + 16 + (code & 15)])); }
        const float bmax = bv[0];
#pragma unroll
        for (int p = 0; p < 16; ++p) { bv[p] = __expf(bv[p] - bmax); sm += bv[p]; }
        const float inv = 1.f / sm;
        const size_t o = ((size_t)(t0 + lane) * 8 + h) * 16;
#pragma unroll
        for (int q = 0; q < 4; ++q) { *(f32x4*)(PG + o + q * 4) = (f32x4){bv[q * 4] * inv, bv[q * 4 + 1] * inv, bv[q * 4 + 2] * inv, bv[q * 4 + 3] * inv};
            *(u32x4*)(PIDX + o + q * 4) = (u32x4){idx[q * 4], idx[q * 4 + 1], idx[q * 4 + 2], idx[q * 4 + 3]}; }
    }
}

__device__ __forceinline__ float gelu_tanh(float a) { const float u = 0.7978845608028654f * (a + 0.044715f * a * a * a); const float t = 1.f - 2.f / (1.f + __expf(2.f * u)); return 0.5f * a * (1.f + t); }
struct Row8 { u32x4 r[2]; };
__device__ __forceinline__ void ld_row8(Row8& R, const unsigned char* tab, int e, int lane) {
    const u32x4* rp = (const u32x4*)(tab + (size_t)e * DM);
    R.r[0] = rp[lane]; R.r[1] = rp[64 + lane];
}
__device__ __forceinline__ float dot_row8(const Row8& R, const float (&h)[32]) {
    float s0 = 0.f, s1 = 0.f, s2 = 0.f, s3 = 0.f;
#pragma unroll
    for (int j = 0; j < 2; ++j)
#pragma unroll
        for (int q = 0; q < 4; ++q) { const unsigned w = R.r[j][q]; const f32x2 lo = __builtin_amdgcn_cvt_pk_f32_fp8(w, false), hi = __builtin_amdgcn_cvt_pk_f32_fp8(w, true);
            s0 = fmaf(lo[0], h[j * 16 + q * 4 + 0], s0); s1 = fmaf(lo[1], h[j * 16 + q * 4 + 1], s1); s2 = fmaf(hi[0], h[j * 16 + q * 4 + 2], s2); s3 = fmaf(hi[1], h[j * 16 + q * 4 + 3], s3); }
    return (s0 + s1) + (s2 + s3);
}
__device__ __forceinline__ void fma_row8(float (&out)[32], const Row8& R, float w) {
#pragma unroll
    for (int j = 0; j < 2; ++j)
#pragma unroll
        for (int q = 0; q < 4; ++q) { const unsigned x = R.r[j][q]; const f32x2 lo = __builtin_amdgcn_cvt_pk_f32_fp8(x, false), hi = __builtin_amdgcn_cvt_pk_f32_fp8(x, true);
            out[j * 16 + q * 4 + 0] = fmaf(w, lo[0], out[j * 16 + q * 4 + 0]); out[j * 16 + q * 4 + 1] = fmaf(w, lo[1], out[j * 16 + q * 4 + 1]);
            out[j * 16 + q * 4 + 2] = fmaf(w, hi[0], out[j * 16 + q * 4 + 2]); out[j * 16 + q * 4 + 3] = fmaf(w, hi[1], out[j * 16 + q * 4 + 3]); }
}
__device__ __forceinline__ float reduce4(float s0, float s1, float s2, float s3, int lane) {
    const bool hi = (lane & 32) != 0, b4 = (lane & 16) != 0;
    const float r0 = xor32_partner(hi ? s0 : s2, lane), r1 = xor32_partner(hi ? s1 : s3, lane);
    const float a0 = (hi ? s2 : s0) + r0, a1 = (hi ? s3 : s1) + r1;
    const float r = swz_xor<16>(b4 ? a0 : a1);
    float b = (b4 ? a1 : a0) + r;
    b += swz_xor<8>(b); b += swz_xor<4>(b); b += swz_xor<2>(b); b += swz_xor<1>(b);
    return b;
}
__device__ __forceinline__ float rl_f(float v, int l) { return __uint_as_float(__builtin_amdgcn_readlane(__float_as_uint(v), l)); }
__device__ __forceinline__ void peer_expert_phase(const Ctx& F, CParams& P, int layer, int m_rows, bool last, bool dry) {
    const unsigned char* EU = F.ws + WS_EU + (size_t)layer * NEXP * DM; const unsigned char* EV = F.ws + WS_EV + (size_t)layer * NEXP * DM;
    const float* SU = (const float*)(F.ws + WS_SU) + (size_t)layer * NEXP; const float* SV = (const float*)(F.ws + WS_SV) + (size_t)layer * NEXP;
    const bf16_t* H = (const bf16_t*)(F.ws + WS_H); float* X = (float*)(F.ws + WS_X);
    const int* PIDX = (const int*)(F.ws + WS_PIDX); const float* PG = (const float*)(F.ws + WS_PG);
    const float* mod = (const float*)(F.ws + WS_MOD) + (size_t)layer * 3 * 12288;
    const int lane = F.lane;
    for (int t = F.vcu * 8 + F.wid; t < m_rows; t += F.G * 8) {
        float hf[32];
#pragma unroll
        for (int j = 0; j < 2; ++j) { const u32x4* hp = (const u32x4*)(H + (size_t)t * DM + j * 1024 + lane * 16); const u32x4 w0 = hp[0], w1 = hp[1];
#pragma unroll
            for (int q = 0; q < 4; ++q) { hf[j * 16 + q * 2] = bf_lo(w0[q]); hf[j * 16 + q * 2 + 1] = bf_hi(w0[q]); hf[j * 16 + 8 + q * 2] = bf_lo(w1[q]); hf[j * 16 + 8 + q * 2 + 1] = bf_hi(w1[q]); } }
        int id[2]; float wv[2];
        id[0] = PIDX[(size_t)t * 128 + lane]; id[1] = PIDX[(size_t)t * 128 + 64 + lane];
#pragma unroll
        for (int half = 0; half < 2; ++half) {
            const int idr = id[half]; float acc = 0.f;
            const float gk = PG[(size_t)t * 128 + half * 64 + lane], su = SU[idr], sv = SV[idr];
            Row8 A[4], B[4];
#pragma unroll
            for (int q = 0; q < 4; ++q) ld_row8(A[q], EU, __builtin_amdgcn_readlane(idr, q), lane);
#pragma unroll 1
            for (int k = 0; k < 64; k += 8) {
#pragma unroll
                for (int q = 0; q < 4; ++q) ld_row8(B[q], EU, __builtin_amdgcn_readlane(idr, k + 4 + q), lane);
                { const float b = reduce4(dot_row8(A[0], hf), dot_row8(A[1], hf), dot_row8(A[2], hf), dot_row8(A[3], hf), lane);
#pragma unroll
                  for (int q = 0; q < 4; ++q) { const float tq = rl_f(b, 16 * q); acc = (lane == k + q) ? tq : acc; } }
                if (k + 8 < 64) {
#pragma unroll
                    for (int q = 0; q < 4; ++q) ld_row8(A[q], EU, __builtin_amdgcn_readlane(idr, k + 8 + q), lane); }
                { const float b = reduce4(dot_row8(B[0], hf), dot_row8(B[1], hf), dot_row8(B[2], hf), dot_row8(B[3], hf), lane);
#pragma unroll
                  for (int q = 0; q < 4; ++q) { const float tq = rl_f(b, 16 * q); acc = (lane == k + 4 + q) ? tq : acc; } }
            }
            wv[half] = gk * gelu_tanh(acc * su) * sv;
        }
        float out[32];
#pragma unroll
        for (int i = 0; i < 32; ++i) out[i] = 0.f;
#pragma unroll
        for (int half = 0; half < 2; ++half) {
            const int idr = id[half]; const float wr = wv[half];
            Row8 A[4], B[4];
#pragma unroll
            for (int q = 0; q < 4; ++q) ld_row8(A[q], EV, __builtin_amdgcn_readlane(idr, q), lane);
#pragma unroll 1
            for (int k = 0; k < 64; k += 8) {
#pragma unroll
                for (int q = 0; q < 4; ++q) ld_row8(B[q], EV, __builtin_amdgcn_readlane(idr, k + 4 + q), lane);
#pragma unroll
                for (int q = 0; q < 4; ++q) fma_row8(out, A[q], rl_f(wr, k + q));
                if (k + 8 < 64) {
#pragma unroll
                    for (int q = 0; q < 4; ++q) ld_row8(A[q], EV, __builtin_amdgcn_readlane(idr, k + 8 + q), lane); }
#pragma unroll
                for (int q = 0; q < 4; ++q) fma_row8(out, B[q], rl_f(wr, k + 4 + q));
            }
        }
        const float* gate = mod + (size_t)vsel_of_row(t) * 12288 + 5 * DM;
        float* xr = X + (size_t)t * DM; float* dst = dry ? (float*)(F.ws + WS_OF) + (size_t)t * DM : (last ? P.out + (size_t)t * DM : xr);
#pragma unroll
        for (int j = 0; j < 2; ++j)
#pragma unroll
            for (int q = 0; q < 4; ++q) { const int c = j * 1024 + lane * 16 + q * 4; const f32x4 xo = *(const f32x4*)(xr + c), g = *(const f32x4*)(gate + c);
                f32x4 y; y[0] = xo[0] + g[0] * out[j * 16 + q * 4 + 0]; y[1] = xo[1] + g[1] * out[j * 16 + q * 4 + 1]; y[2] = xo[2] + g[2] * out[j * 16 + q * 4 + 2]; y[3] = xo[3] + g[3] * out[j * 16 + q * 4 + 3];
                *(f32x4*)(dst + c) = y; }
    }
}

constexpr int N_PHASES = 1 + 2 * 11 + 2 * 10;
__global__ void __launch_bounds__(512, 2) mk_fwd(Params Pval) {
    extern __shared__ __attribute__((aligned(16))) unsigned char lds_raw[];
    LAS unsigned char* ldsl = (LAS unsigned char*)lds_raw;
    volatile LAS unsigned* misc = (volatile LAS unsigned*)(ldsl + LDS_MISC);
    if (threadIdx.x < 16) misc[threadIdx.x] = 0u;
    __syncthreads();
    XcdBarrier bar = xcd_barrier_post((unsigned*)(Pval.ws + WS_CTL) + 1024, misc);
    const int wid0 = __builtin_amdgcn_readfirstlane((int)threadIdx.x >> 6);
    const int lo = Pval.ph_lo, hi = Pval.ph_hi; int ph = 0;
#define MKCTX() Ctx F; { const int lane_ = fresh_lane(); int wid_ = wid0; asm volatile("" : "+s"(wid_)); const int tid_ = wid_ * 64 + lane_; F.tid = tid_; F.lane = lane_; F.wid = wid_; \
        int G_ = gridDim.x, bx_ = blockIdx.x; asm volatile("" : "+s"(G_), "+s"(bx_)); F.G = G_; F.vcu = (G_ % 8 == 0) ? (bx_ % 8) * (G_ / 8) + bx_ / 8 : bx_; F.bx = bx_; } \
        unsigned long long kp_ = (unsigned long long)__builtin_amdgcn_kernarg_segment_ptr(); asm volatile("" : "+s"(kp_)); CParams& P = *(CParams*)kp_; \
        F.ws = P.ws; F.lds = (char*)lds_raw; unsigned char* ws = F.ws; (void)ws; \
        bf16_t* Hb = (bf16_t*)(ws + WS_H); bf16_t* P1 = (bf16_t*)(ws + WS_P1); float* X = (float*)(ws + WS_X); const float* mod = (const float*)(ws + WS_MOD); (void)Hb; (void)P1; (void)X; (void)mod;
#define PHASE(cls, ...) do { if (ph >= lo && ph < hi) { if constexpr ((PH_MASK >> (cls)) & 1u) { \
        if constexpr ((PH_DOUBLE >> (cls)) & 1u) { const bool dry = true; (void)dry; MKCTX(); __VA_ARGS__; __syncthreads(); } \
        { const bool dry = false; (void)dry; MKCTX(); __VA_ARGS__; } } if (ph + 1 < hi) { int w0_ = wid0; asm volatile("" : "+s"(w0_)); xcd_barrier(bar, w0_ == 0 && fresh_lane() == 0); } } ++ph; } while (0)

    PHASE(0, prologue_phase(F, P));
#pragma unroll 1
    for (int layer = 0; layer < DEPTH; ++layer) {
        const int e = layer >> 1; const bool even = (layer & 1) == 0, lastl = layer == DEPTH - 1;
        const int m_post = lastl ? TL : TT;
        PHASE(1, norm_phase(F, P, layer, 0, TT));
        PHASE(2, { const bf16_t* W = even ? (const bf16_t*)(ws + WS_WINAB) + (size_t)e * AB_INP * DM : (const bf16_t*)(ws + WS_WINC) + (size_t)e * C_IN * DM;
                const int N = even ? AB_INP : C_IN;
                pg8::Gemm g{Hb, W, TT, N, DM, DM}; pg8::StaticOrder S; S.init(TT, N, F.G, F.bx);
                pg8::EpiBf16 E{P1, N};
                pg8::gemm_phase<pg8::EpiBf16, pg8::StaticOrder>(ldsl, g, S, E, F.wid); });
        if (even) {
            PHASE(3, { { pg8::Gemm g{P1, (const bf16_t*)(ws + WS_WUQ) + (size_t)e * 1536 * 768, TT, 1536, 768, AB_INP}; pg8::StaticOrder S; S.init(TT, 1536, F.G, F.bx);
                      pg8::EpiBf16 E{(bf16_t*)(ws + WS_QA), 1536};
                      pg8::gemm_phase<pg8::EpiBf16, pg8::StaticOrder>(ldsl, g, S, E, F.wid); }
                    { pg8::Gemm g{P1 + 768, (const bf16_t*)(ws + WS_WUKV) + (size_t)e * 2048 * 512, TT, 2048, 512, AB_INP}; pg8::StaticOrder S; S.init(TT, 2048, F.G, F.bx);
                      pg8::EpiBf16 E{(bf16_t*)(ws + WS_KV), 2048};
                      pg8::gemm_phase<pg8::EpiBf16, pg8::StaticOrder>(ldsl, g, S, E, F.wid); } });
            PHASE(4, qkv_even_phase(F, P, e));
            PHASE(5, { if constexpr (ATT_SEL & 1) attn_phase<192, MLA_SD, 3072, 8, 8, 8>(F, (const bf16_t*)(ws + WS_Q1), (const bf16_t*)(ws + WS_K1), (const bf16_t*)(ws + WS_V1), (float*)(ws + WS_OF), 0, !lastl);
                    if constexpr (ATT_SEL & 2) attn_phase<64, 2, 3072, 16, 16, 8>(F, (const bf16_t*)(ws + WS_Q2), (const bf16_t*)(ws + WS_K2), (const bf16_t*)(ws + WS_V2), (float*)(ws + WS_OF), 1024, !lastl); });
            PHASE(6, merge_even_phase(F, P, e, layer, m_post));
        } else {
            PHASE(7, qkv_odd_phase(F, P, e));
            PHASE(8, attn_phase<128, GQA_SD, 2048, 16, 4, 4>(F, (const bf16_t*)(ws + WS_Q1), (const bf16_t*)(ws + WS_K1), (const bf16_t*)(ws + WS_V1), (float*)(ws + WS_OF), 0, !lastl));
            PHASE(9, merge_odd_phase(F, m_post));
        }
        PHASE(10, { const bf16_t* W = even ? (const bf16_t*)(ws + WS_WOUTAB) + (size_t)e * DM * DM : (const bf16_t*)(ws + WS_WOUTC) + (size_t)e * DM * DM;
                pg8::Gemm g{(const bf16_t*)(ws + WS_AO), W, m_post, DM, DM, DM}; pg8::StaticOrder S; S.init(m_post, DM, F.G, F.bx);
                pg8::EpiResid E{X, mod + (size_t)layer * 3 * 12288, 2};
                pg8::gemm_phase<pg8::EpiResid, pg8::StaticOrder>(ldsl, g, S, E, F.wid); });
        PHASE(1, norm_phase(F, P, layer, 1, m_post));
        PHASE(11, { pg8::Gemm g{Hb, (const bf16_t*)(ws + WS_WPQ) + (size_t)layer * DM * DM, m_post, DM, DM, DM}; pg8::StaticOrder S; S.init(m_post, DM, F.G, F.bx);
                pg8::EpiBf16 E{(bf16_t*)(ws + WS_PQ), DM};
                pg8::gemm_phase<pg8::EpiBf16, pg8::StaticOrder>(ldsl, g, S, E, F.wid); });
        PHASE(12, peer_select_phase(F, layer, m_post));
        PHASE(13, peer_expert_phase(F, P, layer, m_post, lastl, dry));
    }
#undef PHASE
}

extern "C" void kernel_launch(void* const* d_in, const int* in_sizes, int n_in, void* d_out, int out_size, void* d_ws, size_t ws_size, hipStream_t stream) {
    static int grid = 0;
    if (grid == 0) {
        if (n_in != 28 || ws_size < WS_END) { fprintf(stderr, "kernel_launch: expected 28 inputs and >= %zu bytes of workspace, got %d / %zu\n", (size_t)WS_END, n_in, ws_size); grid = -1; return; }
        int dev = 0, cus = 0, per_cu = 0;
        if (hipGetDevice(&dev) != hipSuccess || hipDeviceGetAttribute(&cus, hipDeviceAttributeMultiprocessorCount, dev) != hipSuccess) { grid = -1; return; }
        if (hipFuncSetAttribute((const void*)mk_fwd, hipFuncAttributeMaxDynamicSharedMemorySize, LDS_BYTES) != hipSuccess) { fprintf(stderr, "kernel_launch: hipFuncSetAttribute failed\n"); grid = -1; return; }
        if (hipOccupancyMaxActiveBlocksPerMultiprocessor(&per_cu, (const void*)mk_fwd, 512, LDS_BYTES) != hipSuccess || per_cu < 1) fprintf(stderr, "kernel_launch: occupancy query says %d\n", per_cu);
        (void)hipGetLastError();
        grid = cus;
    }
    if (grid < 0) return;
    (void)hipMemsetAsync((char*)d_ws + WS_CTL, 0, CTL_BYTES, stream);
    Params p{};
    const float** pf = (const float**)&p;
    for (int i = 0; i < 28; ++i) pf[i] = (const float*)d_in[i];
    p.out = (float*)d_out; p.ws = (unsigned char*)d_ws;
#if MK_PER_PHASE_LAUNCH
    for (int i = 0; i < N_PHASES; ++i) { p.ph_lo = i; p.ph_hi = i + 1; hipLaunchKernelGGL(mk_fwd, dim3(grid), dim3(512), LDS_BYTES, stream, p); }
#else
    p.ph_lo = 0; p.ph_hi = N_PHASES;
    hipLaunchKernelGGL(mk_fwd, dim3(grid), dim3(512), LDS_BYTES, stream, p);
#endif
    const hipError_t le = hipPeekAtLastError();
    if (le != hipSuccess) fprintf(stderr, "kernel_launch: launch failed: %s\n", hipGetErrorName(le));
}
```

Baseline: 14.92 ms.

## Write bf16 attention output directly, fuse next-layer norm into PEER epilogue, vectorize QKV prep

The attention epilogue now packs the fp32 accumulators to bf16 with a lane swizzle and writes them straight into the AO buffer (or a bf16 scratch for the differential heads). This removes the odd-layer merge phase and the fp32 round-trip through the OF workspace. The PEER expert epilogue also computes the next layer's pre-norm and modulation, so the per-layer norm phase only runs for layer 0, cutting phases and grid barriers. QKV-prep and merge phases switch to 16-lane groups with 8-wide vector loads and stores and hoisted gain loads. This adds register pressure in the PEER epilogue and rounds attention output to bf16 earlier.

```diff
diff --git a/kernel.hip b/kernel.hip
--- a/kernel.hip
+++ b/kernel.hip
@@ -419,7 +419,7 @@
 template <int DQK> struct ScaleOf { static constexpr float scale = DQK == 192 ? 0.07216878364870322f : (DQK == 128 ? 0.08838834764831845f : 0.125f); };
 template <int DQK, int SDEPTH, int QL, int ldq, int ldk, int ldv, int ldo>
 __device__ __forceinline__ void attn_body(const bf16_t* __restrict__ Qb, const bf16_t* __restrict__ Kh, const bf16_t* __restrict__ Vh,
-                                          float* __restrict__ Ob, int seq, char* lds, int tid_in) {
+                                          bf16_t* __restrict__ Ob, int seq, char* lds, int tid_in) {
     constexpr float C = ScaleOf<DQK>::scale * 1.4426950408889634f, thr_raw = THR / ScaleOf<DQK>::scale;
     constexpr int RS = DQK * 2 + 16  , SHM_K = KVBLK * RS, NKP = DQK / 64, KPR = DQK / 8;
     const int tid_l = tid_in * 64 + fresh_lane();
@@ -478,11 +478,15 @@
     float rli[16];
 #pragma unroll
     for (int r = 0; r < 16; ++r) rli[r] = __builtin_amdgcn_rcpf(li_l[crow(r, hi)]);
-    float* Ow = Ob + (size_t)(wid * QBLK) * ldo;
-#pragma unroll
-    for (int r = 0; r < 16; ++r) { const int orow = crow(r, hi);
-#pragma unroll
-        for (int d0 = 0; d0 < 4; ++d0) Ow[(size_t)orow * ldo + d0 * 32 + r32] = o[d0][r] * rli[r]; }
+    bf16_t* Ow = Ob + (size_t)(wid * QBLK) * ldo + (r32 & ~1);
+    const bool odd = (r32 & 1) != 0;
+#pragma unroll
+    for (int r = 0; r < 16; r += 2) { const int orow = crow(r, hi) + (odd ? 1 : 0);
+#pragma unroll
+        for (int d0 = 0; d0 < 4; ++d0) { const float a = o[d0][r] * rli[r], b = o[d0][r + 1] * rli[r + 1];
+            const float recv = swz_xor<1>(odd ? a : b);
+            const unsigned w = odd ? cvtpk(recv, b) : cvtpk(a, recv);
+            *(unsigned*)(Ow + (size_t)orow * ldo + d0 * 32) = w; } }
     __syncthreads();
 #undef SLOAD
 #undef SWRITE
@@ -491,7 +495,7 @@
 }
 template <int DQK, int QL, int ldq, int ldk, int ldv, int ldo>
 __device__ __forceinline__ void attn_body_simple(const bf16_t* __restrict__ Qb, const bf16_t* __restrict__ Kh, const bf16_t* __restrict__ Vh,
-                                                 float* __restrict__ Ob, int seq, char* lds, int tid_in) {
+                                                 bf16_t* __restrict__ Ob, int seq, char* lds, int tid_in) {
     constexpr float C = ScaleOf<DQK>::scale * 1.4426950408889634f, thr_raw = THR / ScaleOf<DQK>::scale;
     constexpr int RS = DQK * 2 + 16  , SHM_K = KVBLK * RS, NKP = DQK / 64, KPR = DQK / 8;
     const int tid_l = tid_in * 64 + fresh_lane();
@@ -544,11 +548,15 @@
     float rli[16];
 #pragma unroll
     for (int r = 0; r < 16; ++r) rli[r] = __builtin_amdgcn_rcpf(li_l[crow(r, hi)]);
-    float* Ow = Ob + (size_t)(wid * QBLK) * ldo;
-#pragma unroll
-    for (int r = 0; r < 16; ++r) { const int orow = crow(r, hi);
-#pragma unroll
-        for (int d0 = 0; d0 < 4; ++d0) Ow[(size_t)orow * ldo + d0 * 32 + r32] = o[d0][r] * rli[r]; }
+    bf16_t* Ow = Ob + (size_t)(wid * QBLK) * ldo + (r32 & ~1);
+    const bool odd = (r32 & 1) != 0;
+#pragma unroll
+    for (int r = 0; r < 16; r += 2) { const int orow = crow(r, hi) + (odd ? 1 : 0);
+#pragma unroll
+        for (int d0 = 0; d0 < 4; ++d0) { const float a = o[d0][r] * rli[r], b = o[d0][r + 1] * rli[r + 1];
+            const float recv = swz_xor<1>(odd ? a : b);
+            const unsigned w = odd ? cvtpk(recv, b) : cvtpk(a, recv);
+            *(unsigned*)(Ow + (size_t)orow * ldo + d0 * 32) = w; } }
     __syncthreads();
 #undef SLOAD
 #undef SWRITE
@@ -687,22 +695,28 @@
     }
 }
 
-__device__ __forceinline__ void rope16(float& x0, float& x1, int l2, int row, int col, const float* t16) {
-    const int o = 2 * l2, seg = o >> 5, i = o & 31, f = i & 15, pos = seg ? col : row; const bool first = i < 16;
-    const float p0 = swz_xor<8>(x0), p1 = swz_xor<8>(x1);
-    const f32x4 cs = *(const f32x4*)(t16 + (pos * 16 + f) * 2);
-    if (first) { x0 = x0 * cs[0] - p0 * cs[1]; x1 = x1 * cs[2] - p1 * cs[3]; }
-    else       { x0 = p0 * cs[1] + x0 * cs[0]; x1 = p1 * cs[3] + x1 * cs[2]; }
-}
-__device__ __forceinline__ void rope32(float& x0, float& x1, int l2, int pos, const float* t32) {
-    const int i = 2 * l2, f = i & 31; const bool first = i < 32;
-    const float p0 = swz_xor<16>(x0), p1 = swz_xor<16>(x1);
-    const f32x4 cs = *(const f32x4*)(t32 + (pos * 32 + f) * 2);
-    if (first) { x0 = x0 * cs[0] - p0 * cs[1]; x1 = x1 * cs[2] - p1 * cs[3]; }
-    else       { x0 = p0 * cs[1] + x0 * cs[0]; x1 = p1 * cs[3] + x1 * cs[2]; }
-}
-__device__ __forceinline__ void ldpair(const bf16_t* p, float& a, float& b) { const unsigned w = *(const unsigned*)p; a = bf_lo(w); b = bf_hi(w); }
-__device__ __forceinline__ void stpair(bf16_t* p, float a, float b) { *(unsigned*)p = cvt_pk_bf16(a, b); }
+__device__ __forceinline__ float grp16_sum(float v) { v += swz_xor<8>(v); v += swz_xor<4>(v); v += swz_xor<2>(v); v += swz_xor<1>(v); return v; }
+__device__ __forceinline__ void rope4(float (&x)[4], int q16, int row, int col, const float* t16) {
+    const int seg = q16 >> 3, f0 = (q16 & 3) * 4, pos = seg ? col : row; const bool first = (q16 & 7) < 4;
+    const f32x4 c0 = *(const f32x4*)(t16 + (pos * 16 + f0) * 2), c1 = *(const f32x4*)(t16 + (pos * 16 + f0) * 2 + 4);
+    const float cs[4] = {c0[0], c0[2], c1[0], c1[2]}, sn[4] = {c0[1], c0[3], c1[1], c1[3]};
+#pragma unroll
+    for (int e = 0; e < 4; ++e) { const float p = swz_xor<4>(x[e]); x[e] = first ? x[e] * cs[e] - p * sn[e] : p * sn[e] + x[e] * cs[e]; }
+}
+__device__ __forceinline__ void rope8(float (&x)[8], int q16, int row, int col, const float* t32) {
+    const int seg = q16 >> 3, f0 = (q16 & 3) * 8, pos = seg ? col : row; const bool first = (q16 & 7) < 4;
+    const float* tp = t32 + (pos * 32 + f0) * 2;
+#pragma unroll
+    for (int q = 0; q < 4; ++q) { const f32x4 c = *(const f32x4*)(tp + q * 4);
+#pragma unroll
+        for (int s = 0; s < 2; ++s) { const int e = q * 2 + s; const float cs = c[s * 2], sn = c[s * 2 + 1]; const float p = swz_xor<4>(x[e]); x[e] = first ? x[e] * cs - p * sn : p * sn + x[e] * cs; } }
+}
+__device__ __forceinline__ void ld8bf(const bf16_t* p, float (&x)[8]) { const u32x4 w = *(const u32x4*)p;
+#pragma unroll
+    for (int q = 0; q < 4; ++q) { x[q * 2] = bf_lo(w[q]); x[q * 2 + 1] = bf_hi(w[q]); } }
+__device__ __forceinline__ void ld4bf(const bf16_t* p, float (&x)[4]) { const u32x2 w = *(const u32x2*)p; x[0] = bf_lo(w.x); x[1] = bf_hi(w.x); x[2] = bf_lo(w.y); x[3] = bf_hi(w.y); }
+__device__ __forceinline__ void st8bf(bf16_t* p, const float (&x)[8]) { u32x4 w; w.x = cvt_pk_bf16(x[0], x[1]); w.y = cvt_pk_bf16(x[2], x[3]); w.z = cvt_pk_bf16(x[4], x[5]); w.w = cvt_pk_bf16(x[6], x[7]); *(u32x4*)p = w; }
+__device__ __forceinline__ void st4bf(bf16_t* p, const float (&x)[4]) { u32x2 w; w.x = cvt_pk_bf16(x[0], x[1]); w.y = cvt_pk_bf16(x[2], x[3]); *(u32x2*)p = w; }
 
 __device__ __forceinline__ void qkv_even_phase(const Ctx& F, CParams& P, int e) {
     const bf16_t* P1 = (const bf16_t*)(F.ws + WS_P1); const bf16_t* QA = (const bf16_t*)(F.ws + WS_QA); const bf16_t* KV = (const bf16_t*)(F.ws + WS_KV);
@@ -710,61 +724,70 @@
     bf16_t* Qd = (bf16_t*)(F.ws + WS_Q2); bf16_t* Kd = (bf16_t*)(F.ws + WS_K2); bf16_t* Vd = (bf16_t*)(F.ws + WS_V2);
     const float* t16 = (const float*)(F.ws + WS_TAB16);
     const float* gqa = P.g_qn_a + e * 192; const float* gka = P.g_kn_a + e * 192; const float* gqb = P.g_qn_b + e * 64; const float* gkb = P.g_kn_b + e * 64;
-    const int l2 = F.lane & 31, hw = F.lane >> 5;
+    const int q16 = F.lane & 15, grp = F.lane >> 4;
+    float gq_n[8], gq_r[4], gk_n[8], gk_r[4], gqd[4], gkd[4];
+#pragma unroll
+    for (int i = 0; i < 8; ++i) { gq_n[i] = gqa[q16 * 8 + i]; gk_n[i] = gka[q16 * 8 + i]; }
+#pragma unroll
+    for (int i = 0; i < 4; ++i) { gq_r[i] = gqa[128 + q16 * 4 + i]; gk_r[i] = gka[128 + q16 * 4 + i]; gqd[i] = gqb[q16 * 4 + i]; gkd[i] = gkb[q16 * 4 + i]; }
     for (int t = F.vcu * 8 + F.wid; t < TT; t += F.G * 8) {
         const bool latent = t < TL; const int s = t & (SEQ - 1), row = s >> 6, col = s & 63; const int kr = krow_of(t);
         const bf16_t* p1 = P1 + (size_t)t * AB_INP;
         float ss = 0.f;
 #pragma unroll
-        for (int j = 0; j < 3; ++j) { const u32x2 w = *(const u32x2*)(p1 + j * 256 + F.lane * 4); const float a = bf_lo(w.x), b = bf_hi(w.x), c = bf_lo(w.y), d = bf_hi(w.y); ss += a * a + b * b + c * c + d * d; }
+        for (int j = 0; j < 3; ++j) { float x[4]; ld4bf(p1 + j * 256 + F.lane * 4, x); ss += x[0] * x[0] + x[1] * x[1] + x[2] * x[2] + x[3] * x[3]; }
         ss = wave_sum(ss); const float rstd_q = rsqrtf(ss * (1.f / 768.f) + EPS);
         float s2 = 0.f;
-        { const u32x4 w = *(const u32x4*)(p1 + 768 + F.lane * 8);
-#pragma unroll
-          for (int q = 0; q < 4; ++q) { const float a = bf_lo(w[q]), b = bf_hi(w[q]); s2 += a * a + b * b; } }
+        { float x[8]; ld8bf(p1 + 768 + F.lane * 8, x);
+#pragma unroll
+          for (int i = 0; i < 8; ++i) s2 += x[i] * x[i]; }
         s2 = wave_sum(s2); const float rstd_kv = rsqrtf(s2 * (1.f / 512.f) + EPS);
-#pragma unroll 1
-        for (int it = 0; it < 4; ++it) { const int h = it * 2 + hw; const bf16_t* src = QA + (size_t)t * 1536 + h * 192 + 2 * l2;
-            float x[3][2]; float sq = 0.f;
-#pragma unroll
-            for (int c = 0; c < 3; ++c) { ldpair(src + c * 64, x[c][0], x[c][1]); x[c][0] *= rstd_q; x[c][1] *= rstd_q; sq += x[c][0] * x[c][0] + x[c][1] * x[c][1]; }
-            sq = hw_sum(sq); const float r = rsqrtf(sq * (1.f / 192.f) + EPS);
-#pragma unroll
-            for (int c = 0; c < 3; ++c) { x[c][0] *= r * gqa[c * 64 + 2 * l2]; x[c][1] *= r * gqa[c * 64 + 2 * l2 + 1]; }
-            if (latent) rope16(x[2][0], x[2][1], l2, row, col, t16);
-            bf16_t* dst = Qm + ((size_t)t * 8 + h) * 192 + 2 * l2;
-#pragma unroll
-            for (int c = 0; c < 3; ++c) stpair(dst + c * 64, x[c][0], x[c][1]); }
-#pragma unroll 1
-        for (int it = 0; it < 4; ++it) { const int h = it * 2 + hw; const bf16_t* src = KV + (size_t)t * 2048 + h * 256 + 2 * l2;
-            float x[3][2]; float sq = 0.f;
-#pragma unroll
-            for (int c = 0; c < 2; ++c) { ldpair(src + c * 64, x[c][0], x[c][1]); x[c][0] *= rstd_kv; x[c][1] *= rstd_kv; }
-            ldpair(p1 + 1280 + 2 * l2, x[2][0], x[2][1]);
-#pragma unroll
-            for (int c = 0; c < 3; ++c) sq += x[c][0] * x[c][0] + x[c][1] * x[c][1];
-            sq = hw_sum(sq); const float r = rsqrtf(sq * (1.f / 192.f) + EPS);
-#pragma unroll
-            for (int c = 0; c < 3; ++c) { x[c][0] *= r * gka[c * 64 + 2 * l2]; x[c][1] *= r * gka[c * 64 + 2 * l2 + 1]; }
-            if (latent) rope16(x[2][0], x[2][1], l2, row, col, t16);
-            bf16_t* dst = Km + ((size_t)kr * 8 + h) * 192 + 2 * l2;
-#pragma unroll
-            for (int c = 0; c < 3; ++c) stpair(dst + c * 64, x[c][0], x[c][1]);
-            bf16_t* dv = Vm + ((size_t)kr * 8 + h) * 128 + 2 * l2;
-#pragma unroll
-            for (int c = 0; c < 2; ++c) { float a, b; ldpair(src + 128 + c * 64, a, b); stpair(dv + c * 64, a * rstd_kv, b * rstd_kv); } }
-#pragma unroll 1
-        for (int it = 0; it < 8; ++it) { const int hm = it * 2 + hw;
-            float a, b; ldpair(p1 + 1344 + hm * 64 + 2 * l2, a, b);
-            float sq = hw_sum(a * a + b * b); float r = rsqrtf(sq * (1.f / 64.f) + EPS);
-            a *= r * gqb[2 * l2]; b *= r * gqb[2 * l2 + 1];
-            if (latent) rope16(a, b, l2, row, col, t16);
-            stpair(Qd + ((size_t)t * 16 + hm) * 64 + 2 * l2, a, b);
-            ldpair(p1 + 2368 + hm * 64 + 2 * l2, a, b);
-            sq = hw_sum(a * a + b * b); r = rsqrtf(sq * (1.f / 64.f) + EPS);
-            a *= r * gkb[2 * l2]; b *= r * gkb[2 * l2 + 1];
-            if (latent) rope16(a, b, l2, row, col, t16);
-            stpair(Kd + ((size_t)kr * 16 + hm) * 64 + 2 * l2, a, b); }
+        float kro[4]; ld4bf(p1 + 1280 + q16 * 4, kro);
+#pragma unroll
+        for (int ps = 0; ps < 2; ++ps) { const int h = ps * 4 + grp; const bf16_t* src = QA + (size_t)t * 1536 + h * 192;
+            float xn[8], xr[4]; ld8bf(src + q16 * 8, xn); ld4bf(src + 128 + q16 * 4, xr);
+            float sq = 0.f;
+#pragma unroll
+            for (int i = 0; i < 8; ++i) { xn[i] *= rstd_q; sq += xn[i] * xn[i]; }
+#pragma unroll
+            for (int i = 0; i < 4; ++i) { xr[i] *= rstd_q; sq += xr[i] * xr[i]; }
+            sq = grp16_sum(sq); const float r = rsqrtf(sq * (1.f / 192.f) + EPS);
+#pragma unroll
+            for (int i = 0; i < 8; ++i) xn[i] *= r * gq_n[i];
+#pragma unroll
+            for (int i = 0; i < 4; ++i) xr[i] *= r * gq_r[i];
+            if (latent) rope4(xr, q16, row, col, t16);
+            bf16_t* dst = Qm + ((size_t)t * 8 + h) * 192; st8bf(dst + q16 * 8, xn); st4bf(dst + 128 + q16 * 4, xr); }
+#pragma unroll
+        for (int ps = 0; ps < 2; ++ps) { const int h = ps * 4 + grp; const bf16_t* src = KV + (size_t)t * 2048 + h * 256;
+            float xn[8], xr[4], xv[8]; ld8bf(src + q16 * 8, xn); ld8bf(src + 128 + q16 * 8, xv);
+            float sq = 0.f;
+#pragma unroll
+            for (int i = 0; i < 8; ++i) { xn[i] *= rstd_kv; xv[i] *= rstd_kv; sq += xn[i] * xn[i]; }
+#pragma unroll
+            for (int i = 0; i < 4; ++i) { xr[i] = kro[i]; sq += xr[i] * xr[i]; }
+            sq = grp16_sum(sq); const float r = rsqrtf(sq * (1.f / 192.f) + EPS);
+#pragma unroll
+            for (int i = 0; i < 8; ++i) xn[i] *= r * gk_n[i];
+#pragma unroll
+            for (int i = 0; i < 4; ++i) xr[i] *= r * gk_r[i];
+            if (latent) rope4(xr, q16, row, col, t16);
+            bf16_t* dst = Km + ((size_t)kr * 8 + h) * 192; st8bf(dst + q16 * 8, xn); st4bf(dst + 128 + q16 * 4, xr);
+            st8bf(Vm + ((size_t)kr * 8 + h) * 128 + q16 * 8, xv); }
+#pragma unroll
+        for (int ps = 0; ps < 4; ++ps) { const int hm = ps * 4 + grp;
+            float x[4]; ld4bf(p1 + 1344 + hm * 64 + q16 * 4, x);
+            float sq = grp16_sum(x[0] * x[0] + x[1] * x[1] + x[2] * x[2] + x[3] * x[3]); float r = rsqrtf(sq * (1.f / 64.f) + EPS);
+#pragma unroll
+            for (int i = 0; i < 4; ++i) x[i] *= r * gqd[i];
+            if (latent) rope4(x, q16, row, col, t16);
+            st4bf(Qd + ((size_t)t * 16 + hm) * 64 + q16 * 4, x);
+            ld4bf(p1 + 2368 + hm * 64 + q16 * 4, x);
+            sq = grp16_sum(x[0] * x[0] + x[1] * x[1] + x[2] * x[2] + x[3] * x[3]); r = rsqrtf(sq * (1.f / 64.f) + EPS);
+#pragma unroll
+            for (int i = 0; i < 4; ++i) x[i] *= r * gkd[i];
+            if (latent) rope4(x, q16, row, col, t16);
+            st4bf(Kd + ((size_t)kr * 16 + hm) * 64 + q16 * 4, x); }
 #pragma unroll
         for (int j = 0; j < 2; ++j) *(u32x4*)(Vd + (size_t)kr * 1024 + j * 512 + F.lane * 8) = *(const u32x4*)(p1 + 3392 + j * 512 + F.lane * 8);
     }
@@ -773,31 +796,31 @@
     const bf16_t* P1 = (const bf16_t*)(F.ws + WS_P1);
     bf16_t* Qc = (bf16_t*)(F.ws + WS_Q1); bf16_t* Kc = (bf16_t*)(F.ws + WS_K1); bf16_t* Vc = (bf16_t*)(F.ws + WS_V1);
     const float* t32 = (const float*)(F.ws + WS_TAB32);
-    const float* gq = P.g_qn_c + e * 128; const float* gk = P.g_kn_c + e * 128;
-    const int l2 = F.lane & 31, hw = F.lane >> 5;
+    const int q16 = F.lane & 15, grp = F.lane >> 4;
+    float gq[8], gk[8];
+#pragma unroll
+    for (int i = 0; i < 8; ++i) { gq[i] = P.g_qn_c[e * 128 + q16 * 8 + i]; gk[i] = P.g_kn_c[e * 128 + q16 * 8 + i]; }
     for (int t = F.vcu * 8 + F.wid; t < TT; t += F.G * 8) {
         const bool latent = t < TL; const int s = t & (SEQ - 1), row = s >> 6, col = s & 63; const int kr = krow_of(t);
         const bf16_t* p1 = P1 + (size_t)t * C_IN;
-#pragma unroll 1
-        for (int it = 0; it < 10; ++it) {
-            const bool isq = it < 8; const int h = (isq ? it : it - 8) * 2 + hw;
-            const bf16_t* src = p1 + (isq ? 0 : 2048) + h * 128 + 2 * l2; const float* g = isq ? gq : gk;
-            float x[2][2]; float sq = 0.f;
-#pragma unroll
-            for (int c = 0; c < 2; ++c) { ldpair(src + c * 64, x[c][0], x[c][1]); sq += x[c][0] * x[c][0] + x[c][1] * x[c][1]; }
-            sq = hw_sum(sq); const float r = rsqrtf(sq * (1.f / 128.f) + EPS);
-#pragma unroll
-            for (int c = 0; c < 2; ++c) { x[c][0] *= r * g[c * 64 + 2 * l2]; x[c][1] *= r * g[c * 64 + 2 * l2 + 1]; }
-            if (latent) { rope32(x[0][0], x[0][1], l2, row, t32); rope32(x[1][0], x[1][1], l2, col, t32); }
-            bf16_t* dst = isq ? Qc + ((size_t)t * 16 + h) * 128 + 2 * l2 : Kc + ((size_t)kr * 4 + h) * 128 + 2 * l2;
-#pragma unroll
-            for (int c = 0; c < 2; ++c) stpair(dst + c * 64, x[c][0], x[c][1]); }
+#pragma unroll
+        for (int ps = 0; ps < 5; ++ps) {
+            const bool isq = ps < 4; const int h = isq ? ps * 4 + grp : grp;
+            float x[8]; ld8bf(p1 + (isq ? 0 : 2048) + h * 128 + q16 * 8, x);
+            float sq = 0.f;
+#pragma unroll
+            for (int i = 0; i < 8; ++i) sq += x[i] * x[i];
+            sq = grp16_sum(sq); const float r = rsqrtf(sq * (1.f / 128.f) + EPS);
+#pragma unroll
+            for (int i = 0; i < 8; ++i) x[i] *= r * (isq ? gq[i] : gk[i]);
+            if (latent) rope8(x, q16, row, col, t32);
+            st8bf(isq ? Qc + ((size_t)t * 16 + h) * 128 + q16 * 8 : Kc + ((size_t)kr * 4 + h) * 128 + q16 * 8, x); }
         *(u32x4*)(Vc + (size_t)kr * 512 + F.lane * 8) = *(const u32x4*)(p1 + 2560 + F.lane * 8);
     }
 }
 
 template <int DQK, int SDEPTH, int ldo, int NH, int NKVH, int NVH>
-__device__ __forceinline__ void attn_phase(const Ctx& F, const bf16_t* Qbuf, const bf16_t* Kbuf, const bf16_t* Vbuf, float* OF, int ocol0, bool with_ctx) {
+__device__ __forceinline__ void attn_phase(const Ctx& F, const bf16_t* Qbuf, const bf16_t* Kbuf, const bf16_t* Vbuf, bf16_t* OF, int ocol0, bool with_ctx) {
     constexpr int kv_div = NH / NKVH, v_div = NH / NVH;
     const int n_lat = NH * NB * 32, n_tot = n_lat + (with_ctx ? NH * NB : 0);
     constexpr int ldq = NH * DQK, ldk = NKVH * DQK, ldv = NVH * 128;
@@ -808,39 +831,32 @@
         const bf16_t* Qp = Qbuf + ((size_t)qrow0 * NH + h) * DQK;
         const bf16_t* Kp = Kbuf + ((size_t)kstart * NKVH + h / kv_div) * DQK;
         const bf16_t* Vp = Vbuf + ((size_t)kstart * NVH + h / v_div) * 128;
-        float* Op = OF + (size_t)qrow0 * ldo + ocol0 + h * 128;
+        bf16_t* Op = OF + (size_t)qrow0 * ldo + ocol0 + h * 128;
         if constexpr (SDEPTH == 0) att::attn_body_simple<DQK, (DQK == 192 ? MLA_QL : 0), ldq, ldk, ldv, ldo>(Qp, Kp, Vp, Op, seq, F.lds, F.wid);
         else att::attn_body<DQK, SDEPTH, (DQK == 192 ? MLA_QL : (DQK == 128 ? GQA_QL : 0)), ldq, ldk, ldv, ldo>(Qp, Kp, Vp, Op, seq, F.lds, F.wid);
     }
 }
 
 __device__ __forceinline__ void merge_even_phase(const Ctx& F, CParams& P, int e, int layer, int m_rows) {
-    const float* OF = (const float*)(F.ws + WS_OF); bf16_t* AO = (bf16_t*)(F.ws + WS_AO);
+    const bf16_t* OD = (const bf16_t*)(F.ws + WS_OF); bf16_t* AO = (bf16_t*)(F.ws + WS_AO);
     const float lam = ((const float*)(F.ws + WS_LAM))[e];
     const float lam_init = 0.8f - 0.6f * expf(-0.3f * (float)layer);
-    const float* gs = P.g_sub_b + e * 128;
-    const int l2 = F.lane & 31, hw = F.lane >> 5;
+    const int q16 = F.lane & 15, grp = F.lane >> 4;
+    float gs[8];
+#pragma unroll
+    for (int i = 0; i < 8; ++i) gs[i] = P.g_sub_b[e * 128 + q16 * 8 + i] * (1.f - lam_init);
     for (int t = F.vcu * 8 + F.wid; t < m_rows; t += F.G * 8) {
-        const float* of = OF + (size_t)t * 3072; bf16_t* ao = AO + (size_t)t * DM;
-#pragma unroll
-        for (int j = 0; j < 4; ++j) { const f32x4 v = *(const f32x4*)(of + j * 256 + F.lane * 4); u32x2 w; w.x = cvt_pk_bf16(v[0], v[1]); w.y = cvt_pk_bf16(v[2], v[3]); *(u32x2*)(ao + j * 256 + F.lane * 4) = w; }
-#pragma unroll
-        for (int it = 0; it < 4; ++it) { const int h = it * 2 + hw;
-            const f32x4 o0 = *(const f32x4*)(of + 1024 + (2 * h) * 128 + l2 * 4), o1 = *(const f32x4*)(of + 1024 + (2 * h + 1) * 128 + l2 * 4);
-            f32x4 d = o0 - lam * o1;
-            float sq = hw_sum(d[0] * d[0] + d[1] * d[1] + d[2] * d[2] + d[3] * d[3]);
-            const float r = rsqrtf(sq * (1.f / 128.f) + EPS) * (1.f - lam_init);
-            const f32x4 g = *(const f32x4*)(gs + l2 * 4);
-            u32x2 w; w.x = cvt_pk_bf16(d[0] * r * g[0], d[1] * r * g[1]); w.y = cvt_pk_bf16(d[2] * r * g[2], d[3] * r * g[3]);
-            *(u32x2*)(ao + 1024 + h * 128 + l2 * 4) = w; }
-    }
-}
-__device__ __forceinline__ void merge_odd_phase(const Ctx& F, int m_rows) {
-    const float* OF = (const float*)(F.ws + WS_OF); bf16_t* AO = (bf16_t*)(F.ws + WS_AO);
-    for (int t = F.vcu * 8 + F.wid; t < m_rows; t += F.G * 8) {
-        const float* of = OF + (size_t)t * 2048; bf16_t* ao = AO + (size_t)t * DM;
-#pragma unroll
-        for (int j = 0; j < 8; ++j) { const f32x4 v = *(const f32x4*)(of + j * 256 + F.lane * 4); u32x2 w; w.x = cvt_pk_bf16(v[0], v[1]); w.y = cvt_pk_bf16(v[2], v[3]); *(u32x2*)(ao + j * 256 + F.lane * 4) = w; }
+        const bf16_t* od = OD + (size_t)t * DM; bf16_t* ao = AO + (size_t)t * DM + 1024;
+#pragma unroll
+        for (int ps = 0; ps < 2; ++ps) { const int h = ps * 4 + grp;
+            float o0[8], o1[8], d[8]; ld8bf(od + (2 * h) * 128 + q16 * 8, o0); ld8bf(od + (2 * h + 1) * 128 + q16 * 8, o1);
+            float sq = 0.f;
+#pragma unroll
+            for (int i = 0; i < 8; ++i) { d[i] = o0[i] - lam * o1[i]; sq += d[i] * d[i]; }
+            sq = grp16_sum(sq); const float r = rsqrtf(sq * (1.f / 128.f) + EPS);
+#pragma unroll
+            for (int i = 0; i < 8; ++i) d[i] *= r * gs[i];
+            st8bf(ao + h * 128 + q16 * 8, d); }
     }
 }
 
@@ -1011,18 +1027,37 @@
                 for (int q = 0; q < 4; ++q) fma_row8(out, B[q], rl_f(wr, k + 4 + q));
             }
         }
-        const float* gate = mod + (size_t)vsel_of_row(t) * 12288 + 5 * DM;
+        const int vs = vsel_of_row(t);
+        const float* gate = mod + (size_t)vs * 12288 + 5 * DM;
         float* xr = X + (size_t)t * DM; float* dst = dry ? (float*)(F.ws + WS_OF) + (size_t)t * DM : (last ? P.out + (size_t)t * DM : xr);
+        float ssq = 0.f;
 #pragma unroll
         for (int j = 0; j < 2; ++j)
 #pragma unroll
             for (int q = 0; q < 4; ++q) { const int c = j * 1024 + lane * 16 + q * 4; const f32x4 xo = *(const f32x4*)(xr + c), g = *(const f32x4*)(gate + c);
                 f32x4 y; y[0] = xo[0] + g[0] * out[j * 16 + q * 4 + 0]; y[1] = xo[1] + g[1] * out[j * 16 + q * 4 + 1]; y[2] = xo[2] + g[2] * out[j * 16 + q * 4 + 2]; y[3] = xo[3] + g[3] * out[j * 16 + q * 4 + 3];
-                *(f32x4*)(dst + c) = y; }
-    }
-}
-
-constexpr int N_PHASES = 1 + 2 * 11 + 2 * 10;
+                *(f32x4*)(dst + c) = y;
+                out[j * 16 + q * 4 + 0] = y[0]; out[j * 16 + q * 4 + 1] = y[1]; out[j * 16 + q * 4 + 2] = y[2]; out[j * 16 + q * 4 + 3] = y[3];
+                ssq += y[0] * y[0] + y[1] * y[1] + y[2] * y[2] + y[3] * y[3]; }
+        if (!last && !dry) {
+            const float rstd = rsqrtf(wave_sum(ssq) * (1.f / DM) + EPS);
+            const float* gn = P.g_norm1 + (size_t)(layer + 1) * DM;
+            const float* shf = mod + (size_t)3 * 12288 + (size_t)vs * 12288; const float* scl = shf + DM;
+            bf16_t* hrow = (bf16_t*)(F.ws + WS_H) + (size_t)t * DM;
+#pragma unroll
+            for (int j = 0; j < 2; ++j) { u32x4 w[2];
+#pragma unroll
+                for (int q = 0; q < 4; ++q) { const int c = j * 1024 + lane * 16 + q * 4; const f32x4 g = *(const f32x4*)(gn + c), sc = *(const f32x4*)(scl + c), sh = *(const f32x4*)(shf + c);
+                    float y[4];
+#pragma unroll
+                    for (int e2 = 0; e2 < 4; ++e2) y[e2] = (out[j * 16 + q * 4 + e2] * rstd * g[e2]) * (1.f + sc[e2]) + sh[e2];
+                    w[q >> 1][(q & 1) * 2] = cvt_pk_bf16(y[0], y[1]); w[q >> 1][(q & 1) * 2 + 1] = cvt_pk_bf16(y[2], y[3]); }
+                *(u32x4*)(hrow + j * 1024 + lane * 16) = w[0]; *(u32x4*)(hrow + j * 1024 + lane * 16 + 8) = w[1]; }
+        }
+    }
+}
+
+constexpr int N_PHASES = 1 + 2 * 11 + 2 * 9 - 3;
 __global__ void __launch_bounds__(512, 2) mk_fwd(Params Pval) {
     extern __shared__ __attribute__((aligned(16))) unsigned char lds_raw[];
     LAS unsigned char* ldsl = (LAS unsigned char*)lds_raw;
@@ -1046,7 +1081,7 @@
     for (int layer = 0; layer < DEPTH; ++layer) {
         const int e = layer >> 1; const bool even = (layer & 1) == 0, lastl = layer == DEPTH - 1;
         const int m_post = lastl ? TL : TT;
-        PHASE(1, norm_phase(F, P, layer, 0, TT));
+        if (layer == 0) PHASE(1, norm_phase(F, P, layer, 0, TT));
         PHASE(2, { const bf16_t* W = even ? (const bf16_t*)(ws + WS_WINAB) + (size_t)e * AB_INP * DM : (const bf16_t*)(ws + WS_WINC) + (size_t)e * C_IN * DM;
                 const int N = even ? AB_INP : C_IN;
                 pg8::Gemm g{Hb, W, TT, N, DM, DM}; pg8::StaticOrder S; S.init(TT, N, F.G, F.bx);
@@ -1060,13 +1095,12 @@
                       pg8::EpiBf16 E{(bf16_t*)(ws + WS_KV), 2048};
                       pg8::gemm_phase<pg8::EpiBf16, pg8::StaticOrder>(ldsl, g, S, E, F.wid); } });
             PHASE(4, qkv_even_phase(F, P, e));
-            PHASE(5, { if constexpr (ATT_SEL & 1) attn_phase<192, MLA_SD, 3072, 8, 8, 8>(F, (const bf16_t*)(ws + WS_Q1), (const bf16_t*)(ws + WS_K1), (const bf16_t*)(ws + WS_V1), (float*)(ws + WS_OF), 0, !lastl);
-                    if constexpr (ATT_SEL & 2) attn_phase<64, 2, 3072, 16, 16, 8>(F, (const bf16_t*)(ws + WS_Q2), (const bf16_t*)(ws + WS_K2), (const bf16_t*)(ws + WS_V2), (float*)(ws + WS_OF), 1024, !lastl); });
+            PHASE(5, { if constexpr (ATT_SEL & 1) attn_phase<192, MLA_SD, 2048, 8, 8, 8>(F, (const bf16_t*)(ws + WS_Q1), (const bf16_t*)(ws + WS_K1), (const bf16_t*)(ws + WS_V1), (bf16_t*)(ws + WS_AO), 0, !lastl);
+                    if constexpr (ATT_SEL & 2) attn_phase<64, 2, 2048, 16, 16, 8>(F, (const bf16_t*)(ws + WS_Q2), (const bf16_t*)(ws + WS_K2), (const bf16_t*)(ws + WS_V2), (bf16_t*)(ws + WS_OF), 0, !lastl); });
             PHASE(6, merge_even_phase(F, P, e, layer, m_post));
         } else {
             PHASE(7, qkv_odd_phase(F, P, e));
-            PHASE(8, attn_phase<128, GQA_SD, 2048, 16, 4, 4>(F, (const bf16_t*)(ws + WS_Q1), (const bf16_t*)(ws + WS_K1), (const bf16_t*)(ws + WS_V1), (float*)(ws + WS_OF), 0, !lastl));
-            PHASE(9, merge_odd_phase(F, m_post));
+            PHASE(8, attn_phase<128, GQA_SD, 2048, 16, 4, 4>(F, (const bf16_t*)(ws + WS_Q1), (const bf16_t*)(ws + WS_K1), (const bf16_t*)(ws + WS_V1), (bf16_t*)(ws + WS_AO), 0, !lastl));
         }
         PHASE(10, { const bf16_t* W = even ? (const bf16_t*)(ws + WS_WOUTAB) + (size_t)e * DM * DM : (const bf16_t*)(ws + WS_WOUTC) + (size_t)e * DM * DM;
                 pg8::Gemm g{(const bf16_t*)(ws + WS_AO), W, m_post, DM, DM, DM}; pg8::StaticOrder S; S.init(m_post, DM, F.G, F.bx);
```

Result: faster. 14.35 ms (-3.8%).
